# Kernel optimization log

Hardware: AMD Instinct MI355X
Metric: run time of the kernel (lower is better)

The kernel has to match this reference:

```python
"""Hybrid parallel-head-group decoder layer (Hymba-style integration).

Each layer:
  h   = RMSNorm(x)
  p   = h @ w_in  (one combined projection; columns partitioned among head groups)
  A   = sliding-window GQA (window 128) + learned per-head sinks + shared T5 relative bias, QK-norm
  B   = forgetting attention (FoX): softmax logits + cumulative log forget-gate bias, QK-norm
  x   = x + concat(A, B) @ w_out
  x   = x + PEER(RMSNorm(x))   (product-key retrieval over n_keys^2 single-neuron experts)

Input x: (BATCH, SEQ, D_MODEL) float32. Output: (BATCH, SEQ, D_MODEL).
"""
import math
import jax, jax.numpy as jnp
from jax import lax

D_MODEL = 1024
BATCH = 4
SEQ = 4096
DEPTH = 1

HEAD_DIM = 64
N_SWA_HEADS = 8
N_SWA_KV_HEADS = 2
SWA_GROUP = N_SWA_HEADS // N_SWA_KV_HEADS
N_FOX_HEADS = 8
MIX_WIDTH = (N_SWA_HEADS + N_FOX_HEADS) * HEAD_DIM
WINDOW = 128
BLOCK = 128
N_BUCKETS = 32
MAX_DISTANCE = 128
N_KEYS = 128
N_EXPERTS = N_KEYS * N_KEYS
PEER_HEADS = 8
PEER_TOPK = 16
D_KEY = 256
D_HALF = D_KEY // 2
PEER_CHUNK = 128
EPS = 1e-6
NEG = -1e30

Q_A = N_SWA_HEADS * HEAD_DIM
KV_A = N_SWA_KV_HEADS * HEAD_DIM
QKV_B = N_FOX_HEADS * HEAD_DIM
SPLITS = [Q_A, Q_A + KV_A, Q_A + 2 * KV_A, Q_A + 2 * KV_A + QKV_B,
          Q_A + 2 * KV_A + 2 * QKV_B, Q_A + 2 * KV_A + 3 * QKV_B]
IN_WIDTH = Q_A + 2 * KV_A + 3 * QKV_B + N_FOX_HEADS


def rms_norm(x, g):
    xf = x.astype(jnp.float32)
    y = xf * lax.rsqrt(jnp.mean(xf * xf, axis=-1, keepdims=True) + EPS)
    return (y * g.astype(jnp.float32)).astype(x.dtype)


def t5_bucket(d):
    """Causal T5 bucket of distance d = t - s (int32, >= 0 where used)."""
    n = jnp.maximum(d, 0)
    max_exact = N_BUCKETS // 2
    nf = jnp.maximum(n, 1).astype(jnp.float32)
    large = max_exact + (jnp.log(nf / max_exact) / math.log(MAX_DISTANCE / max_exact)
                         * (N_BUCKETS - max_exact)).astype(jnp.int32)
    large = jnp.minimum(large, N_BUCKETS - 1)
    return jnp.where(n < max_exact, n, large)


def swa_attention(q, k, v, sinks, rel_bias):
    """q: (B,S,Hq,dh); k,v: (B,S,Hkv,dh); sinks: (Hq,); rel_bias: (N_BUCKETS,Hq)."""
    B, S = q.shape[0], q.shape[1]
    nb = S // BLOCK
    qb = q.reshape(B, nb, BLOCK, N_SWA_KV_HEADS, SWA_GROUP, HEAD_DIM)

    def band(t):
        tp = jnp.pad(t, ((0, 0), (BLOCK, 0), (0, 0), (0, 0)))
        tb = tp.reshape(B, nb + 1, BLOCK, N_SWA_KV_HEADS, HEAD_DIM)
        return jnp.concatenate([tb[:, :-1], tb[:, 1:]], axis=2)

    kb, vb = band(k), band(v)
    logits = jnp.einsum('bnqhgd,bnchd->bnhgqc', qb, kb).astype(jnp.float32) * (HEAD_DIM ** -0.5)
    qi = jnp.arange(BLOCK)[:, None]
    ci = jnp.arange(2 * BLOCK)[None, :]
    dist = qi + BLOCK - ci
    in_band = (dist >= 0) & (dist < WINDOW)
    bias = rel_bias.astype(jnp.float32)[t5_bucket(dist)]
    bias = bias.transpose(2, 0, 1).reshape(N_SWA_KV_HEADS, SWA_GROUP, BLOCK, 2 * BLOCK)
    key_pos = jnp.arange(nb)[:, None] * BLOCK - BLOCK + ci
    valid = in_band[None] & (key_pos >= 0)[:, None, :]
    logits = jnp.where(valid[None, :, None, None], logits + bias, NEG)
    sink = jnp.broadcast_to(sinks.astype(jnp.float32).reshape(N_SWA_KV_HEADS, SWA_GROUP, 1, 1),
                            logits.shape[:-1] + (1,))
    probs = jax.nn.softmax(jnp.concatenate([logits, sink], axis=-1), axis=-1)[..., :-1]
    out = jnp.einsum('bnhgqc,bnchd->bnqhgd', probs.astype(v.dtype), vb)
    return out.reshape(B, S, N_SWA_HEADS * HEAD_DIM)


def fox_attention(q, k, v, log_f):
    """q,k,v: (B,S,H,dh); log_f: (B,S,H) float32 log forget gates."""
    B, S = q.shape[0], q.shape[1]
    nb = S // BLOCK
    F = jnp.cumsum(log_f, axis=1).transpose(0, 2, 1)
    qb = q.reshape(B, nb, BLOCK, N_FOX_HEADS, HEAD_DIM).transpose(1, 0, 2, 3, 4)
    Fq = F.reshape(B, N_FOX_HEADS, nb, BLOCK).transpose(2, 0, 1, 3)
    kpos = jnp.arange(S)

    def one_block(args):
        i, qi, fq = args
        logits = jnp.einsum('bqhd,bkhd->bhqk', qi, k).astype(jnp.float32) * (HEAD_DIM ** -0.5)
        logits = logits + fq[..., None] - F[:, :, None, :]
        qpos = i * BLOCK + jnp.arange(BLOCK)
        causal = kpos[None, :] <= qpos[:, None]
        probs = jax.nn.softmax(jnp.where(causal, logits, NEG), axis=-1)
        return jnp.einsum('bhqk,bkhd->bqhd', probs.astype(v.dtype), v)

    out = lax.map(one_block, (jnp.arange(nb), qb, Fq))
    return out.transpose(1, 0, 2, 3, 4).reshape(B, S, N_FOX_HEADS * HEAD_DIM)


def peer_ffn(x, w_query, sub_keys1, sub_keys2, expert_u, expert_v):
    """x: (B,S,D); product-key retrieval of single-neuron experts."""
    B, S, D = x.shape
    xt = x.reshape((B * S) // PEER_CHUNK, PEER_CHUNK, D)

    def chunk(xc):
        qv = (xc @ w_query).reshape(PEER_CHUNK, PEER_HEADS, 2, D_HALF)
        s1 = jnp.einsum('thd,nd->thn', qv[:, :, 0], sub_keys1).astype(jnp.float32)
        s2 = jnp.einsum('thd,nd->thn', qv[:, :, 1], sub_keys2).astype(jnp.float32)
        v1, i1 = lax.top_k(s1, PEER_TOPK)
        v2, i2 = lax.top_k(s2, PEER_TOPK)
        cand_s = (v1[..., :, None] + v2[..., None, :]).reshape(PEER_CHUNK, PEER_HEADS, PEER_TOPK * PEER_TOPK)
        cand_i = (i1[..., :, None] * N_KEYS + i2[..., None, :]).reshape(PEER_CHUNK, PEER_HEADS, PEER_TOPK * PEER_TOPK)
        top_s, pos = lax.top_k(cand_s, PEER_TOPK)
        eidx = jnp.take_along_axis(cand_i, pos, axis=-1)
        g = jax.nn.softmax(top_s, axis=-1)
        pre = jnp.einsum('td,thkd->thk', xc, expert_u[eidx]).astype(jnp.float32)
        coef = (g * jax.nn.gelu(pre, approximate=False)).astype(xc.dtype)
        return jnp.einsum('thk,thkd->td', coef, expert_v[eidx])

    return lax.map(chunk, xt).reshape(B, S, D)


def setup_inputs(seed: int = 0) -> dict:
    key = jax.random.key(seed)
    ks = jax.random.split(key, 20)
    f32 = jnp.float32
    nrm = lambda k, shape, s: (jax.random.normal(k, shape, f32) * s).astype(f32)
    gain = lambda k, shape: (1.0 + 0.02 * jax.random.normal(k, shape, f32)).astype(f32)
    return {
        "x": nrm(ks[0], (BATCH, SEQ, D_MODEL), 1.0),
        "rel_bias": nrm(ks[1], (N_BUCKETS, N_SWA_HEADS), 0.5),
        "norm_mix": gain(ks[2], (DEPTH, D_MODEL)),
        "w_in": nrm(ks[3], (DEPTH, D_MODEL, IN_WIDTH), D_MODEL ** -0.5),
        "q_norm_a": gain(ks[4], (DEPTH, HEAD_DIM)),
        "k_norm_a": gain(ks[5], (DEPTH, HEAD_DIM)),
        "q_norm_b": gain(ks[6], (DEPTH, HEAD_DIM)),
        "k_norm_b": gain(ks[7], (DEPTH, HEAD_DIM)),
        "b_forget": jax.random.uniform(ks[8], (DEPTH, N_FOX_HEADS), f32, 1.0, 5.0),
        "sinks": nrm(ks[9], (DEPTH, N_SWA_HEADS), 0.5),
        "w_out": nrm(ks[10], (DEPTH, MIX_WIDTH, D_MODEL), MIX_WIDTH ** -0.5),
        "norm_ffn": gain(ks[11], (DEPTH, D_MODEL)),
        "w_query": nrm(ks[12], (DEPTH, D_MODEL, PEER_HEADS * D_KEY), D_MODEL ** -0.5),
        "sub_keys1": nrm(ks[13], (DEPTH, N_KEYS, D_HALF), D_HALF ** -0.5),
        "sub_keys2": nrm(ks[14], (DEPTH, N_KEYS, D_HALF), D_HALF ** -0.5),
        "expert_u": nrm(ks[15], (DEPTH, N_EXPERTS, D_MODEL), D_MODEL ** -0.5),
        "expert_v": nrm(ks[16], (DEPTH, N_EXPERTS, D_MODEL), (PEER_HEADS * PEER_TOPK) ** -0.5),
    }


def reference(x, rel_bias, norm_mix, w_in, q_norm_a, k_norm_a, q_norm_b, k_norm_b, b_forget,
              sinks, w_out, norm_ffn, w_query, sub_keys1, sub_keys2, expert_u, expert_v):
    B, S = x.shape[0], x.shape[1]
    for l in range(DEPTH):
        h = rms_norm(x, norm_mix[l])
        proj = h @ w_in[l]
        qa, ka, va, qb, kb, vb, fb = jnp.split(proj, SPLITS, axis=-1)
        qa = rms_norm(qa.reshape(B, S, N_SWA_HEADS, HEAD_DIM), q_norm_a[l])
        ka = rms_norm(ka.reshape(B, S, N_SWA_KV_HEADS, HEAD_DIM), k_norm_a[l])
        va = va.reshape(B, S, N_SWA_KV_HEADS, HEAD_DIM)
        qb = rms_norm(qb.reshape(B, S, N_FOX_HEADS, HEAD_DIM), q_norm_b[l])
        kb = rms_norm(kb.reshape(B, S, N_FOX_HEADS, HEAD_DIM), k_norm_b[l])
        vb = vb.reshape(B, S, N_FOX_HEADS, HEAD_DIM)
        log_f = jax.nn.log_sigmoid(fb.astype(jnp.float32) + b_forget[l].astype(jnp.float32))
        mix = jnp.concatenate([swa_attention(qa, ka, va, sinks[l], rel_bias),
                               fox_attention(qb, kb, vb, log_f)], axis=-1)
        x = x + mix @ w_out[l]
        x = x + peer_ffn(rms_norm(x, norm_ffn[l]), w_query[l], sub_keys1[l], sub_keys2[l],
                         expert_u[l], expert_v[l])
    return x
```

## Files before the change

kernel.hip:

```cpp
#include <hip/hip_runtime.h>
#include <cstdint>
#include <cstdio>
namespace pg8 {
#define PG8_LAS __attribute__((address_space(3)))
typedef unsigned short bf16_t;
typedef short bf16x8 __attribute__((ext_vector_type(8)));
typedef float f32x4 __attribute__((ext_vector_type(4)));
typedef unsigned u32x4 __attribute__((ext_vector_type(4)));
constexpr int BM = 256, BK = 64, HALF = 128, HTB = HALF * BK * 2  , STAGE_BYTES = 8 * HTB, NXCD = 8, WGM = 8;

__host__ __device__ __forceinline__ int lds_byte(int r, int c) { const int st = (r >> 4) * 2 + (c >> 5), rr = r & 15, cc = c & 31, ob = rr * 64 + cc * 2; return st * 1024 + (ob ^ (((ob >> 9) & 1) << 5)); }
__host__ __device__ __forceinline__ void stage_rc(int b, int& R, int& C) { const int st = b / 1024, sb = b % 1024, swz = sb ^ (((sb >> 9) & 1) << 5); R = (st >> 1) * 16 + swz / 64; C = (st & 1) * 32 + (swz % 64) / 2; }
__host__ __device__ __forceinline__ int perm32(int rho) { const int n = rho >> 4, i = rho & 15; return 8 * (i >> 2) + 4 * n + (i & 3); }

struct Unit { int pm, pn; };
struct Gemm { const bf16_t* A; const bf16_t* Bt; int M, N, K; };

struct StaticOrder {
    int nM, nN, nwg, G, c;
    __host__ __device__ void init(int M, int N, int G_, int c_) { nM = M / BM; nN = N / BM; nwg = nM * nN; G = G_; c = c_; }
    __host__ __device__ bool next(int i, Unit& u) const {
        const long L = (long)i * G + c; if (L >= nwg) return false;
        int wgid = (int)L; { const int q = nwg / NXCD, r = nwg % NXCD, xcd = wgid % NXCD, off = wgid / NXCD; wgid = (xcd < r ? xcd * (q + 1) : r * (q + 1) + (xcd - r) * q) + off; }
        const int nig = WGM * nN, gid = wgid / nig, fm = gid * WGM, gsz = (nM - fm) < WGM ? (nM - fm) : WGM;
        u.pm = fm + ((wgid % nig) % gsz); u.pn = (wgid % nig) / gsz; return true;
    }
    __device__ __forceinline__ void a_ready(const Unit&) const {}
    __device__ __forceinline__ void done(const Unit&) const {}
};

__device__ __forceinline__ unsigned cvt_pk_bf16(float lo, float hi) { unsigned r; asm volatile("v_cvt_pk_bf16_f32 %0, %1, %2" : "=v"(r) : "v"(lo), "v"(hi)); return r; }
typedef float f32x2 __attribute__((ext_vector_type(2)));
template <class Epi, class Sched, bool ALIGN_EPI = false, bool SP2 = false>
__device__ __forceinline__ void gemm_phase(PG8_LAS unsigned char* lds, const Gemm g, const Sched& S, const Epi& E) {
    int tid_ = threadIdx.x; asm volatile("" : "+v"(tid_));
    const int tid = tid_, wid = __builtin_amdgcn_readfirstlane(tid >> 6), lane = tid & 63, wr = wid >> 2, wc = wid & 3, fr = lane & 15, fq = lane >> 4;
    const int K = g.K, nt = K / BK;
    unsigned voffA[2], voffB[2];
#pragma unroll
    for (int i = 0; i < 2; ++i) { int R, C; stage_rc(tid * 16 + i * 8192, R, C); const int Rb = Epi::PERM ? ((R & ~31) + perm32(R & 31)) : R;
        voffA[i] = (unsigned)(R * K + C) * 2u; voffB[i] = (unsigned)(Rb * K + C) * 2u; }
    const size_t kstep = (size_t)(BK * 2);
    const size_t hstep = (size_t)HALF * K * 2;
    const size_t tstep = 2 * hstep;
    const unsigned ldsw = (unsigned)wid * 1024u;
    const int aoff = lds_byte(wr * 64 + fr, fq * 8), boff = lds_byte(wc * 32 + fr, fq * 8);
#define PG8_SA(b, h) (((b) * 2 + (h)) * HTB)
#define PG8_SB(b, h) ((4 + (b) * 2 + (h)) * HTB)
#define PG8_STAGE(bufoff, gbase, voff) do { _Pragma("unroll") for (int _i = 0; _i < 2; ++_i) \
        __builtin_amdgcn_global_load_lds((const unsigned*)((const char*)(gbase) + (voff)[_i]), (PG8_LAS unsigned*)(lds + (bufoff) + ldsw + _i * 8192), 16, 0, 0); } while (0)
#define PG8_LDA(dst, b, h) do { _Pragma("unroll") for (int m = 0; m < 4; ++m) _Pragma("unroll") for (int k = 0; k < 2; ++k) dst[m][k] = *(const PG8_LAS bf16x8*)(lds + PG8_SA(b, h) + aoff + m * 2048 + k * 1024); } while (0)
#define PG8_LDB(dst, b, h) do { _Pragma("unroll") for (int n = 0; n < 2; ++n) _Pragma("unroll") for (int k = 0; k < 2; ++k) dst[n][k] = *(const PG8_LAS bf16x8*)(lds + PG8_SB(b, h) + boff + n * 2048 + k * 1024); } while (0)
#define PG8_MMA(ai, bj, At, Bt) do { __builtin_amdgcn_s_setprio(1); _Pragma("unroll") for (int m = 0; m < 4; ++m) _Pragma("unroll") for (int n = 0; n < 2; ++n) _Pragma("unroll") for (int k = 0; k < 2; ++k) \
        acc[ai][bj][m][n] = __builtin_amdgcn_mfma_f32_16x16x32_bf16(Bt[n][k], At[m][k], acc[ai][bj][m][n], 0, 0, 0); __builtin_amdgcn_s_setprio(0); } while (0)
#define PG8_WAIT_V(n) asm volatile("s_waitcnt vmcnt(" #n ")" ::: "memory")
#define PG8_WAIT_L(n) asm volatile("s_waitcnt lgkmcnt(" #n ")" ::: "memory")
#define PG8_BAR __builtin_amdgcn_s_barrier()
#define PG8_SCHED __builtin_amdgcn_sched_barrier(0)
    Unit cur, nxt; int ui = 0;
    if (!S.next(0, cur)) return;
    f32x4 acc[2][2][4][2];
#pragma unroll
    for (int a = 0; a < 2; ++a)
#pragma unroll
        for (int b = 0; b < 2; ++b)
#pragma unroll
            for (int m = 0; m < 4; ++m)
#pragma unroll
                for (int n = 0; n < 2; ++n) acc[a][b][m][n] = (f32x4){0.f, 0.f, 0.f, 0.f};
    bf16x8 At[4][2], B0[2][2], B1[2][2];
    const char* cA = (const char*)g.A + (size_t)cur.pm * tstep; const char* cB = (const char*)g.Bt + (size_t)cur.pn * tstep;
    S.a_ready(cur);
    if constexpr (SP2) {
        PG8_STAGE(PG8_SB(0, 0), cB, voffB); PG8_STAGE(PG8_SB(0, 1), cB + hstep, voffB); PG8_STAGE(PG8_SA(0, 0), cA, voffA); PG8_STAGE(PG8_SA(0, 1), cA + hstep, voffA);
        if (wr == 1) PG8_BAR;
        PG8_WAIT_V(2); PG8_BAR;
        PG8_STAGE(PG8_SB(1, 0), cB + kstep, voffB); PG8_STAGE(PG8_SA(1, 0), cA + kstep, voffA); PG8_STAGE(PG8_SB(1, 1), cB + hstep + kstep, voffB);
        PG8_WAIT_V(6); PG8_BAR;
    } else {
        PG8_STAGE(PG8_SB(0, 0), cB, voffB); PG8_STAGE(PG8_SA(0, 0), cA, voffA); PG8_STAGE(PG8_SB(0, 1), cB + hstep, voffB); PG8_STAGE(PG8_SA(0, 1), cA + hstep, voffA);
        if (wr == 1) PG8_BAR;
        PG8_WAIT_V(4); PG8_BAR;
        PG8_STAGE(PG8_SB(1, 0), cB + kstep, voffB); PG8_STAGE(PG8_SA(1, 0), cA + kstep, voffA); PG8_STAGE(PG8_SB(1, 1), cB + hstep + kstep, voffB);
        PG8_WAIT_V(6); PG8_BAR;
    }
    for (;;) {
        const bool has_next = S.next(ui + 1, nxt);
        const char* nA = has_next ? (const char*)g.A + (size_t)nxt.pm * tstep : cA; const char* nB = has_next ? (const char*)g.Bt + (size_t)nxt.pn * tstep : cB;
        for (int t = 0; t < nt; t += 2) {
            const bool last = (t == nt - 2);
            const char* a1 = cA + (size_t)(t + 1) * kstep;
            const char* a2 = last ? nA : cA + (size_t)(t + 2) * kstep; const char* b2 = last ? nB : cB + (size_t)(t + 2) * kstep;
            const char* a3 = a2 + kstep; const char* b3 = b2 + kstep;
            if (last && has_next) S.a_ready(nxt);
            if constexpr (SP2) {
            PG8_LDB(B0, 0, 0); PG8_LDB(B1, 0, 1); PG8_SCHED; PG8_LDA(At, 0, 0); PG8_STAGE(PG8_SA(1, 1), a1 + hstep, voffA);
            PG8_WAIT_V(8); PG8_WAIT_L(0); PG8_BAR; PG8_MMA(0, 0, At, B0); PG8_MMA(0, 1, At, B1); PG8_BAR; PG8_SCHED;
            PG8_LDA(At, 0, 1); PG8_STAGE(PG8_SB(0, 0), b2, voffB); PG8_STAGE(PG8_SB(0, 1), b2 + hstep, voffB); PG8_STAGE(PG8_SA(0, 0), a2, voffA);
            PG8_WAIT_V(8); PG8_WAIT_L(0); PG8_BAR; PG8_MMA(1, 0, At, B0); PG8_MMA(1, 1, At, B1); PG8_BAR; PG8_SCHED;
            PG8_LDB(B0, 1, 0); PG8_LDB(B1, 1, 1); PG8_SCHED; PG8_LDA(At, 1, 0); PG8_STAGE(PG8_SA(0, 1), a2 + hstep, voffA);
            PG8_WAIT_V(8); PG8_WAIT_L(0); PG8_BAR; PG8_MMA(0, 0, At, B0); PG8_MMA(0, 1, At, B1); PG8_BAR; PG8_SCHED;
            PG8_LDA(At, 1, 1); PG8_STAGE(PG8_SB(1, 0), b3, voffB); PG8_STAGE(PG8_SB(1, 1), b3 + hstep, voffB); PG8_STAGE(PG8_SA(1, 0), a3, voffA);
            PG8_WAIT_V(8); PG8_WAIT_L(0); PG8_BAR; PG8_MMA(1, 0, At, B0); PG8_MMA(1, 1, At, B1); PG8_BAR; PG8_SCHED;
            } else {
            PG8_LDB(B0, 0, 0); PG8_SCHED; PG8_LDA(At, 0, 0); PG8_STAGE(PG8_SA(1, 1), a1 + hstep, voffA);
            PG8_WAIT_L(8); PG8_BAR; PG8_WAIT_L(0); PG8_MMA(0, 0, At, B0); PG8_BAR; PG8_SCHED;
            PG8_LDB(B1, 0, 1); PG8_STAGE(PG8_SB(0, 0), b2, voffB);
            PG8_BAR; PG8_WAIT_L(0); PG8_MMA(0, 1, At, B1); PG8_BAR;
            PG8_LDA(At, 0, 1); PG8_STAGE(PG8_SA(0, 0), a2, voffA);
            PG8_BAR; PG8_WAIT_L(0); PG8_MMA(1, 0, At, B0); PG8_BAR; PG8_SCHED;
            PG8_STAGE(PG8_SB(0, 1), b2 + hstep, voffB);
            PG8_WAIT_V(6); PG8_BAR; PG8_MMA(1, 1, At, B1); PG8_BAR;
            PG8_LDB(B0, 1, 0); PG8_SCHED; PG8_LDA(At, 1, 0); PG8_STAGE(PG8_SA(0, 1), a2 + hstep, voffA);
            PG8_WAIT_L(8); PG8_BAR; PG8_WAIT_L(0); PG8_MMA(0, 0, At, B0); PG8_BAR; PG8_SCHED;
            PG8_LDB(B1, 1, 1); PG8_STAGE(PG8_SB(1, 0), b3, voffB);
            PG8_BAR; PG8_WAIT_L(0); PG8_MMA(0, 1, At, B1); PG8_BAR;
            PG8_LDA(At, 1, 1); PG8_STAGE(PG8_SA(1, 0), a3, voffA);
            PG8_BAR; PG8_WAIT_L(0); PG8_MMA(1, 0, At, B0); PG8_BAR; PG8_SCHED;
            PG8_STAGE(PG8_SB(1, 1), b3 + hstep, voffB);
            PG8_WAIT_V(6); PG8_BAR; PG8_MMA(1, 1, At, B1); PG8_BAR;
            }
        }
        if constexpr (ALIGN_EPI) { if (wr == 0) PG8_BAR; }
        if constexpr (!Epi::AFTER_DRAIN) { E(acc, cur, wr, wc, fr, fq); S.done(cur); }
        if (!has_next) break;
#pragma unroll
        for (int a = 0; a < 2; ++a)
#pragma unroll
            for (int b = 0; b < 2; ++b)
#pragma unroll
                for (int m = 0; m < 4; ++m)
#pragma unroll
                    for (int n = 0; n < 2; ++n) acc[a][b][m][n] = (f32x4){0.f, 0.f, 0.f, 0.f};
        cur = nxt; cA = nA; cB = nB; ++ui;
        if constexpr (ALIGN_EPI) { if (wr == 1) PG8_BAR; }
    }
    PG8_WAIT_V(0);
    if constexpr (!ALIGN_EPI) { if (wr == 0) PG8_BAR; }
    PG8_BAR;
    if constexpr (Epi::AFTER_DRAIN) { E.fused(acc, cur, wr, wc, fr, fq, lds, wid, lane); S.done(cur); }
#undef PG8_SA
#undef PG8_SB
#undef PG8_STAGE
#undef PG8_LDA
#undef PG8_LDB
#undef PG8_MMA
#undef PG8_WAIT_V
#undef PG8_WAIT_L
#undef PG8_BAR
#undef PG8_SCHED
}
}
namespace mk {
using pg8::bf16_t; using pg8::f32x4; using pg8::u32x4; using pg8::Unit; using pg8::cvt_pk_bf16;
typedef unsigned u32x2 __attribute__((ext_vector_type(2)));
#define LAS __attribute__((address_space(3)))
constexpr int D = 1024, BATCH = 4, SEQ = 4096, M = BATCH * SEQ;
constexpr int INW = 2312, NQKV = 2304, NQ = 2048, NEXP = 16384;
constexpr float EPS = 1e-6f, LOG2E = 1.4426950408889634f, C2 = 0.125f * LOG2E;
constexpr size_t MiB = 1u << 20;
constexpr size_t WS_CTL = 0, WS_WTIN = 1 * MiB, WS_WTOUT = 6 * MiB, WS_WTQ = 8 * MiB, WS_SK = 12 * MiB, WS_LOGF = 13 * MiB, WS_F2 = 13 * MiB + 512 * 1024, WS_SSQ = 14 * MiB,
                 WS_EIDX = 16 * MiB, WS_GATE = 24 * MiB, WS_XN = 32 * MiB, WS_QA = 64 * MiB, WS_KA = 80 * MiB, WS_VA = 84 * MiB, WS_QB = 88 * MiB, WS_KB = 104 * MiB, WS_VB = 120 * MiB,
                 WS_MIX = 136 * MiB, WS_QV = 64 * MiB, WS_EU8 = 168 * MiB, WS_EV8 = 184 * MiB, WS_X1 = 192 * MiB, WS_COEF = 136 * MiB, WS_CSUM = 144 * MiB, WS_SU = 15 * MiB, WS_SV = 15 * MiB + 65536, WS_RR = 15 * MiB + 131072;

__device__ __constant__ unsigned char T5B[128] = {0, 1, 2, 3, 4, 5, 6, 7, 8, 9, 10, 11, 12, 13, 14, 15, 16, 16, 16, 17, 17, 18, 18, 18, 19, 19, 19, 20, 20, 20, 20, 21, 21, 21, 21, 22, 22, 22, 22, 22, 23, 23, 23, 23, 23, 23, 24, 24, 24, 24, 24, 24, 25, 25, 25, 25, 25, 25, 25, 26, 26, 26, 26, 26, 26, 26, 26, 27, 27, 27, 27, 27, 27, 27, 27, 27, 27, 28, 28, 28, 28, 28, 28, 28, 28, 28, 28, 29, 29, 29, 29, 29, 29, 29, 29, 29, 29, 29, 29, 30, 30, 30, 30, 30, 30, 30, 30, 30, 30, 30, 30, 30, 30, 31, 31, 31, 31, 31, 31, 31, 31, 31, 31, 31, 31, 31, 31, 31};

__device__ __forceinline__ float wave_sum(float v) {
#pragma unroll
    for (int o = 1; o < 64; o <<= 1) v += __shfl_xor(v, o);
    return v;
}
__device__ __forceinline__ float bf_lo(unsigned w) { return __uint_as_float(w << 16); }
__device__ __forceinline__ float bf_hi(unsigned w) { return __uint_as_float(w & 0xffff0000u); }

struct EpiQKV {
    static constexpr bool PERM = true, AFTER_DRAIN = false;
    bf16_t *QA, *KA, *VA, *QB, *KB, *VB; const float *gqa, *gka, *gqb, *gkb; const float* rr;
    __device__ __forceinline__ void operator()(const f32x4 (&acc)[2][2][4][2], const Unit& u, int wr, int wc, int fr, int fq) const {
        const int s = u.pn * 4 + wc;
        bf16_t* dst; int pitch; const float* g; float sc = 1.f;
        if (s < 8) { dst = QA + 64 * s; pitch = 512; g = gqa; sc = C2; }
        else if (s < 10) { dst = KA + 64 * (s - 8); pitch = 128; g = gka; }
        else if (s < 12) { dst = VA + 64 * (s - 10); pitch = 128; g = nullptr; }
        else if (s < 20) { dst = QB + 64 * (s - 12); pitch = 512; g = gqb; sc = C2; }
        else if (s < 28) { dst = KB + 64 * (s - 20); pitch = 512; g = gkb; }
        else { dst = VB + 64 * (s - 28); pitch = 512; g = nullptr; }
        f32x4 gv[2][2];
#pragma unroll
        for (int bj = 0; bj < 2; ++bj)
#pragma unroll
            for (int n = 0; n < 2; ++n) gv[bj][n] = g ? *(const f32x4*)(g + 32 * bj + 8 * fq + 4 * n) * sc : (f32x4){1.f, 1.f, 1.f, 1.f};
        const int row0 = u.pm * 256 + wr * 64 + fr;
        float rw[2][4];
#pragma unroll
        for (int ai = 0; ai < 2; ++ai)
#pragma unroll
            for (int m = 0; m < 4; ++m) rw[ai][m] = rr[row0 + ai * 128 + m * 16];
#pragma unroll
        for (int ai = 0; ai < 2; ++ai)
#pragma unroll
            for (int m = 0; m < 4; ++m) {
                float ss = 0.f;
#pragma unroll
                for (int bj = 0; bj < 2; ++bj)
#pragma unroll
                    for (int n = 0; n < 2; ++n) { const f32x4 v = acc[ai][bj][m][n]; ss += (v[0] * v[0] + v[1] * v[1]) + (v[2] * v[2] + v[3] * v[3]); }
                ss += __shfl_xor(ss, 16); ss += __shfl_xor(ss, 32);
                const float rx = rw[ai][m]; const float rs = g ? rsqrtf(ss * (rx * rx) * (1.f / 64.f) + EPS) * rx : rx;
                bf16_t* rowp = dst + (size_t)(row0 + ai * 128 + m * 16) * pitch + 8 * fq;
#pragma unroll
                for (int bj = 0; bj < 2; ++bj) {
                    const f32x4 v0 = acc[ai][bj][m][0] * rs * gv[bj][0], v1 = acc[ai][bj][m][1] * rs * gv[bj][1];
                    u32x4 w; w.x = cvt_pk_bf16(v0[0], v0[1]); w.y = cvt_pk_bf16(v0[2], v0[3]); w.z = cvt_pk_bf16(v1[0], v1[1]); w.w = cvt_pk_bf16(v1[2], v1[3]);
                    *(u32x4*)(rowp + 32 * bj) = w;
                }
            }
    }
};
struct EpiOut {
    static constexpr bool PERM = false, AFTER_DRAIN = false;
    bf16_t* ap; float* ssq;
    __device__ __forceinline__ void operator()(const f32x4 (&acc)[2][2][4][2], const Unit& u, int wr, int wc, int fr, int fq) const {
        const int col0 = u.pn * 256 + wc * 32 + 4 * fq;
        const int row0 = u.pm * 256 + wr * 64 + fr;
#pragma unroll
        for (int ai = 0; ai < 2; ++ai) {
            u32x2 xc[4][2][2];
#pragma unroll
            for (int m = 0; m < 4; ++m)
#pragma unroll
                for (int bj = 0; bj < 2; ++bj)
#pragma unroll
                    for (int n = 0; n < 2; ++n) xc[m][bj][n] = *(const u32x2*)(ap + (size_t)(row0 + ai * 128 + m * 16) * D + col0 + bj * 128 + n * 16);
            __builtin_amdgcn_sched_barrier(0);
#pragma unroll
            for (int m = 0; m < 4; ++m) {
                const int row = row0 + ai * 128 + m * 16; const size_t off = (size_t)row * D + col0; float ss = 0.f;
#pragma unroll
                for (int bj = 0; bj < 2; ++bj)
#pragma unroll
                    for (int n = 0; n < 2; ++n) {
                        const size_t o2 = off + bj * 128 + n * 16;
                        const u32x2 xw = xc[m][bj][n]; const f32x4 v = acc[ai][bj][m][n] + (f32x4){bf_lo(xw.x), bf_hi(xw.x), bf_lo(xw.y), bf_hi(xw.y)};
                        ss += (v[0] * v[0] + v[1] * v[1]) + (v[2] * v[2] + v[3] * v[3]);
                        u32x2 w; w.x = cvt_pk_bf16(v[0], v[1]); w.y = cvt_pk_bf16(v[2], v[3]);
                        *(u32x2*)(ap + o2) = w;
                    }
                ss += __shfl_xor(ss, 16); ss += __shfl_xor(ss, 32);
                if (fq == 0) ssq[(size_t)row * 16 + u.pn * 4 + wc] = ss;
            }
        }
    }
};
struct EpiQV {
    static constexpr bool PERM = true, AFTER_DRAIN = false;
    bf16_t* qv; const float* ssq;
    __device__ __forceinline__ void operator()(const f32x4 (&acc)[2][2][4][2], const Unit& u, int wr, int wc, int fr, int fq) const {
        const int row0 = u.pm * 256 + wr * 64 + fr, col0 = u.pn * 256 + wc * 32 + 8 * fq;
#pragma unroll
        for (int ai = 0; ai < 2; ++ai)
#pragma unroll
            for (int m = 0; m < 4; ++m) {
                const int row = row0 + ai * 128 + m * 16;
                const f32x4* sp = (const f32x4*)(ssq + (size_t)row * 16);
                const f32x4 s0 = sp[0], s1 = sp[1], s2 = sp[2], s3 = sp[3];
                const float tot = ((s0[0] + s0[1]) + (s0[2] + s0[3])) + ((s1[0] + s1[1]) + (s1[2] + s1[3])) + ((s2[0] + s2[1]) + (s2[2] + s2[3])) + ((s3[0] + s3[1]) + (s3[2] + s3[3]));
                const float rs = rsqrtf(tot * (1.f / D) + EPS);
                bf16_t* rowp = qv + (size_t)row * NQ + col0;
#pragma unroll
                for (int bj = 0; bj < 2; ++bj) {
                    const f32x4 v0 = acc[ai][bj][m][0] * rs, v1 = acc[ai][bj][m][1] * rs;
                    u32x4 w; w.x = cvt_pk_bf16(v0[0], v0[1]); w.y = cvt_pk_bf16(v0[2], v0[3]); w.z = cvt_pk_bf16(v1[0], v1[1]); w.w = cvt_pk_bf16(v1[2], v1[3]);
                    *(u32x4*)(rowp + 128 * bj) = w;
                }
            }
    }
};

__device__ __forceinline__ int rowmap_in(int n0) { const int s = n0 >> 6, bj = (n0 >> 5) & 1; return 256 * (s >> 2) + 128 * bj + 32 * (s & 3); }
template <bool MAPIN, bool SCALE = false  >
__device__ __forceinline__ void p0_transpose_item(const float* __restrict__ W, int ldw, int K, int nblk, bf16_t* __restrict__ WT, LAS float* scr, int item, int lane, const float* __restrict__ rsc = nullptr) {
    const int kb = item / nblk, nb = item % nblk, k0 = 64 * kb, n0 = 32 * nb;
    const int r0 = MAPIN ? rowmap_in(n0) : n0;
#pragma unroll 8
    for (int i = 0; i < 32; ++i) { const int kk = 2 * i + (lane >> 5); scr[kk * 33 + (lane & 31)] = W[(size_t)(k0 + kk) * ldw + n0 + (lane & 31)] * (SCALE ? rsc[k0 + kk] : 1.f); }
    asm volatile("s_waitcnt lgkmcnt(0)" ::: "memory");
    const int c = lane & 7;
#pragma unroll
    for (int j = 0; j < 4; ++j) { const int n = (lane >> 3) + 8 * j; const LAS float* s = scr + (8 * c) * 33 + n;
        u32x4 o; o.x = cvt_pk_bf16(s[0 * 33], s[1 * 33]); o.y = cvt_pk_bf16(s[2 * 33], s[3 * 33]); o.z = cvt_pk_bf16(s[4 * 33], s[5 * 33]); o.w = cvt_pk_bf16(s[6 * 33], s[7 * 33]);
        *(u32x4*)(WT + (size_t)(r0 + n) * K + k0 + 8 * c) = o; }
    asm volatile("s_waitcnt lgkmcnt(0)" ::: "memory");
}
__device__ __forceinline__ void p0_keyfold_item(const float* __restrict__ wq, const float* __restrict__ sk1, const float* __restrict__ sk2, const float* __restrict__ g, bf16_t* __restrict__ WT, int item, int lane) {
    typedef short bf16x8s_ __attribute__((ext_vector_type(8)));
    typedef float f32x16_ __attribute__((ext_vector_type(16)));
    const int tile = item & 3, k0 = 32 * ((item >> 2) & 31), hh2 = item >> 7, tl = lane & 31, dg = lane >> 5;
    const float* sp = ((hh2 & 1) ? sk2 : sk1) + (size_t)(32 * tile + tl) * 128 + dg * 8;
    const float* wrow = wq + (size_t)(k0 + tl) * NQ + hh2 * 128 + dg * 8;
    const float gk = g[k0 + tl];
    f32x4 a0[8], a1[8], b0[8], b1[8];
#pragma unroll
    for (int ds = 0; ds < 8; ++ds) { b0[ds] = *(const f32x4*)(wrow + ds * 16); b1[ds] = *(const f32x4*)(wrow + ds * 16 + 4); a0[ds] = *(const f32x4*)(sp + ds * 16); a1[ds] = *(const f32x4*)(sp + ds * 16 + 4); }
    f32x16_ acc;
#pragma unroll
    for (int r = 0; r < 16; ++r) acc[r] = 0.f;
#pragma unroll
    for (int ds = 0; ds < 8; ++ds) {
        const f32x4 p0 = b0[ds] * gk, p1 = b1[ds] * gk;
        const u32x4 bw = {cvt_pk_bf16(p0[0], p0[1]), cvt_pk_bf16(p0[2], p0[3]), cvt_pk_bf16(p1[0], p1[1]), cvt_pk_bf16(p1[2], p1[3])};
        const u32x4 aw = {cvt_pk_bf16(a0[ds][0], a0[ds][1]), cvt_pk_bf16(a0[ds][2], a0[ds][3]), cvt_pk_bf16(a1[ds][0], a1[ds][1]), cvt_pk_bf16(a1[ds][2], a1[ds][3])};
        acc = __builtin_amdgcn_mfma_f32_32x32x16_bf16(__builtin_bit_cast(bf16x8s_, aw), __builtin_bit_cast(bf16x8s_, bw), acc, 0, 0, 0);
    }
    const int odd = tl & 1;
#pragma unroll
    for (int r = 0; r < 16; r += 2) {
        const float own0 = acc[r], own1 = acc[r + 1];
        const float recv = __shfl_xor(odd ? own0 : own1, 1);
        const int n = 32 * tile + ((r + odd) & 3) + 8 * ((r + odd) >> 2) + 4 * dg;
        const unsigned w = odd ? cvt_pk_bf16(recv, own1) : cvt_pk_bf16(own0, recv);
        *(unsigned*)(WT + (size_t)(hh2 * 128 + n) * D + k0 + (tl & ~1)) = w;
    }
}
__device__ __forceinline__ void p0_convert(const float* __restrict__ src, bf16_t* __restrict__ dst, size_t n8, int gw, int NGW, int lane) {
    for (size_t i = (size_t)gw * 64 + lane; i < n8; i += (size_t)NGW * 64) {
        const f32x4 a = ((const f32x4*)src)[2 * i], b = ((const f32x4*)src)[2 * i + 1];
        u32x4 w; w.x = cvt_pk_bf16(a[0], a[1]); w.y = cvt_pk_bf16(a[2], a[3]); w.z = cvt_pk_bf16(b[0], b[1]); w.w = cvt_pk_bf16(b[2], b[3]);
        ((u32x4*)dst)[i] = w;
    }
}
__device__ __forceinline__ void p0_rows(const float* __restrict__ x, const float* __restrict__ g, const float* __restrict__ w_in, const float* __restrict__ bforget, bf16_t* __restrict__ XN, float* __restrict__ RR, float* __restrict__ logf, int gw, int NGW, int lane) {
    f32x4 wa[16], wb[16];
#pragma unroll
    for (int jj = 0; jj < 4; ++jj)
#pragma unroll
        for (int e = 0; e < 4; ++e) { const f32x4* wp = (const f32x4*)(w_in + (size_t)(256 * jj + 4 * lane + e) * INW + NQKV); wa[jj * 4 + e] = wp[0]; wb[jj * 4 + e] = wp[1]; }
    const float bl = bforget[lane & 7];
#pragma unroll 1
    for (int rowb = gw; rowb < M; rowb += 4 * NGW) {
        f32x4 v4[4][4];
#pragma unroll
        for (int r = 0; r < 4; ++r) { const int row = rowb + r * NGW < M ? rowb + r * NGW : rowb; const f32x4* xr = (const f32x4*)(x + (size_t)row * D);
#pragma unroll
            for (int jj = 0; jj < 4; ++jj) v4[r][jj] = __builtin_nontemporal_load(xr + lane + 64 * jj); }
#pragma unroll
        for (int r = 0; r < 4; ++r) {
            const int row = rowb + r * NGW;
            if (row < M) {
                float s = 0.f;
#pragma unroll
                for (int jj = 0; jj < 4; ++jj) { const f32x4 v = v4[r][jj]; s += (v[0] * v[0] + v[1] * v[1]) + (v[2] * v[2] + v[3] * v[3]); }
                s = wave_sum(s);
                const float rs = rsqrtf(s * (1.f / D) + EPS);
                f32x4 pa = {0.f, 0.f, 0.f, 0.f}, pb = {0.f, 0.f, 0.f, 0.f};
#pragma unroll
                for (int jj = 0; jj < 4; ++jj) {
                    const f32x4 v = v4[r][jj]; const f32x4 h = v * rs * ((const f32x4*)g)[lane + 64 * jj];
                    u32x2 w; w.x = cvt_pk_bf16(v[0], v[1]); w.y = cvt_pk_bf16(v[2], v[3]);
                    *(u32x2*)(XN + (size_t)row * D + 256 * jj + 4 * lane) = w;
#pragma unroll
                    for (int e = 0; e < 4; ++e) { pa += wa[jj * 4 + e] * h[e]; pb += wb[jj * 4 + e] * h[e]; }
                }
                float z = 0.f;
#pragma unroll
                for (int j = 0; j < 4; ++j) { const float sa = wave_sum(pa[j]), sb = wave_sum(pb[j]); if (lane == j) z = sa; if (lane == 4 + j) z = sb; }
                if (lane == 8) RR[row] = rs;
                if (lane < 8) { z += bl; logf[(size_t)row * 8 + lane] = fminf(z, 0.f) - log1pf(expf(-fabsf(z))); }
            }
        }
    }
}
__device__ __forceinline__ void p1_cumsum(int bh, LAS float* part, const float* __restrict__ logf, float* __restrict__ F2) {
    const int b = bh >> 3, h = bh & 7, tid = threadIdx.x, lane = tid & 63, wv = tid >> 6;
    float v[8]; float s = 0.f;
#pragma unroll
    for (int i = 0; i < 8; ++i) { s += logf[((size_t)b * SEQ + tid * 8 + i) * 8 + h]; v[i] = s; }
    float inc = s;
#pragma unroll
    for (int o = 1; o < 64; o <<= 1) { const float t = __shfl_up(inc, o); if (lane >= o) inc += t; }
    if (lane == 63) part[wv] = inc;
    __syncthreads();
    float base = inc - s;
    for (int w = 0; w < wv; ++w) base += part[w];
#pragma unroll
    for (int i = 0; i < 8; ++i) F2[(size_t)bh * SEQ + tid * 8 + i] = (base + v[i]) * LOG2E;
    __syncthreads();
}
__device__ __forceinline__ float wave_max(float v) {
#pragma unroll
    for (int o = 1; o < 64; o <<= 1) v = fmaxf(v, __shfl_xor(v, o));
    return v;
}
template <int SIGNED  >
__device__ __forceinline__ void p0_quant4_rows(const float* __restrict__ T, unsigned char* __restrict__ T4, float* __restrict__ SC, int gw, int NGW, int lane) {
    for (int row = gw; row < NEXP; row += NGW) {
        const f32x4* tr = (const f32x4*)(T + (size_t)row * D + 16 * lane);
        f32x4 v[4]; float ss = 0.f;
#pragma unroll
        for (int j = 0; j < 4; ++j) { v[j] = __builtin_nontemporal_load(tr + j); ss += (v[j][0] * v[j][0] + v[j][1] * v[j][1]) + (v[j][2] * v[j][2] + v[j][3] * v[j][3]); }
        ss = wave_sum(ss);
        const float s = fmaxf(0.3352f * sqrtf(ss * (1.f / D)), 1e-30f), inv = 1.f / s;
        u32x2 w;
#pragma unroll
        for (int j2 = 0; j2 < 2; ++j2) {
            unsigned p = 0;
#pragma unroll
            for (int e = 0; e < 4; ++e) {
                const int lo = ((int)fminf(fmaxf(floorf(v[2 * j2][e] * inv), -8.f), 7.f) + (SIGNED == 1 ? 0 : 8)) & 15, hi = (int)fminf(fmaxf(floorf(v[2 * j2 + 1][e] * inv), -8.f), 7.f) & 15;
                p |= ((unsigned)lo | ((unsigned)hi << 4)) << (8 * e);
            }
            w[j2] = p;
        }
        *(u32x2*)(T4 + (size_t)row * 512 + 8 * lane) = w;
        if (lane == 0) SC[row] = s;
    }
}

__device__ __forceinline__ int row16_sum_i(int v) {
    v += __builtin_amdgcn_update_dpp(0, v, 0xB1, 0xf, 0xf, false);
    v += __builtin_amdgcn_update_dpp(0, v, 0x4E, 0xf, 0xf, false);
    v += __builtin_amdgcn_update_dpp(0, v, 0x141, 0xf, 0xf, false);
    v += __builtin_amdgcn_update_dpp(0, v, 0x140, 0xf, 0xf, false);
    return v;
}
typedef int i32x4 __attribute__((ext_vector_type(4)));
typedef float f32x2 __attribute__((ext_vector_type(2)));
__device__ __forceinline__ float ub(unsigned w, int k) { return (float)((w >> (8 * k)) & 0xffu); }

constexpr int GQ_DOT = 0, GQ_TOKC = 4096, GQ_PKL = 4352, GQ_UN = 5376, GQ_H2Q = GQ_UN, GQ_UIMG = GQ_UN + 8192, GQ_VIMG = GQ_UN, GQ_WAVE = 17920;
constexpr int GQ_UROW = 68, GQ_VROW = 36;
static_assert(GQ_UIMG + 16 * GQ_UROW * 4 <= GQ_WAVE && GQ_VIMG + 64 * GQ_VROW * 4 <= GQ_WAVE && 8 * GQ_WAVE <= 147440, "gather LDS");
#define GT_DPP(v, ctrl) __uint_as_float((unsigned)__builtin_amdgcn_update_dpp(0, (int)__float_as_uint(v), ctrl, 0xf, 0xf, false))
__device__ __forceinline__ float wave_max_u(float v) {
    v = fmaxf(v, GT_DPP(v, 0xB1)); v = fmaxf(v, GT_DPP(v, 0x4E)); v = fmaxf(v, GT_DPP(v, 0x141)); v = fmaxf(v, GT_DPP(v, 0x140));
    const int iv = (int)__float_as_uint(v);
    const float a = __uint_as_float((unsigned)__builtin_amdgcn_readlane(iv, 0)), b = __uint_as_float((unsigned)__builtin_amdgcn_readlane(iv, 16)), c = __uint_as_float((unsigned)__builtin_amdgcn_readlane(iv, 32)), d = __uint_as_float((unsigned)__builtin_amdgcn_readlane(iv, 48));
    return fmaxf(fmaxf(a, b), fmaxf(c, d));
}
__device__ __forceinline__ int wave_sum_iu(int v) { v = row16_sum_i(v); return (__builtin_amdgcn_readlane(v, 0) + __builtin_amdgcn_readlane(v, 16)) + (__builtin_amdgcn_readlane(v, 32) + __builtin_amdgcn_readlane(v, 48)); }

template <class Bar>
__device__ __forceinline__ void gather_chunked(const bf16_t* __restrict__ ap, const float* __restrict__ ssq, const float* __restrict__ gffn, const int* __restrict__ eidx, const float* __restrict__ gate,
                                               const unsigned char* __restrict__ EU4, const unsigned char* __restrict__ EV4, const float* __restrict__ SU, const float* __restrict__ SV,
                                               float* __restrict__ out, LAS unsigned char* wl, int tfirst, int tstep, int tstride, int ntb  , int lane, const Bar& bar) {
    const int g8 = lane >> 3, pc = lane & 7, g84 = 4 * g8;
    const unsigned pc16 = (unsigned)pc * 16u;
    LAS int* DOT = (LAS int*)(wl + GQ_DOT); LAS float* TOKC = (LAS float*)(wl + GQ_TOKC); LAS unsigned* PKL = (LAS unsigned*)(wl + GQ_PKL);
    LAS unsigned char* H2Q = wl + GQ_H2Q; LAS int* UIMG = (LAS int*)(wl + GQ_UIMG); LAS int* VIMG = (LAS int*)(wl + GQ_VIMG);
#pragma unroll 1
    for (int tb = 0; tb < ntb; ++tb) {
        const int t0 = tfirst + tb * tstep;
        int ntok = 0; if (t0 < M) { ntok = (M - t0 + tstride - 1) / tstride; ntok = ntok > 8 ? 8 : ntok; }
#pragma unroll 1
        for (int i = 0; i < ntok; ++i) {
            const int t = t0 + i * tstride;
            float rs;
            { const f32x4* sp = (const f32x4*)(ssq + (size_t)t * 16); const f32x4 a = sp[0], b = sp[1], c = sp[2], d = sp[3];
              const float tot = ((a[0] + a[1]) + (a[2] + a[3])) + ((b[0] + b[1]) + (b[2] + b[3])) + ((c[0] + c[1]) + (c[2] + c[3])) + ((d[0] + d[1]) + (d[2] + d[3]));
              rs = rsqrtf(tot * (1.f / D) + EPS); }
            const u32x4* hp = (const u32x4*)(ap + (size_t)t * D + 16 * lane); const u32x4 w0 = hp[0], w1 = hp[1];
            float h[16];
#pragma unroll
            for (int k = 0; k < 4; ++k) { h[2 * k] = bf_lo(w0[k]); h[2 * k + 1] = bf_hi(w0[k]); h[8 + 2 * k] = bf_lo(w1[k]); h[8 + 2 * k + 1] = bf_hi(w1[k]); }
#pragma unroll
            for (int k = 0; k < 4; ++k) { const f32x4 gk = ((const f32x4*)(gffn + 16 * lane))[k]; h[4 * k] *= gk[0]; h[4 * k + 1] *= gk[1]; h[4 * k + 2] *= gk[2]; h[4 * k + 3] *= gk[3]; }
            float am = 0.f;
#pragma unroll
            for (int k = 0; k < 16; ++k) am = fmaxf(am, fabsf(h[k]));
            am = wave_max_u(am);
            const float hinv = am > 0.f ? 119.f / am : 0.f;
            u32x4 qw; int hs = -128;
#pragma unroll
            for (int d = 0; d < 2; ++d) {
                unsigned u[8];
#pragma unroll
                for (int j = 0; j < 8; ++j) u[j] = __float_as_uint(__builtin_fmaf(h[8 * d + j], hinv, 12582920.f));
                const unsigned ba = __builtin_amdgcn_perm(__builtin_amdgcn_perm(u[3], u[2], 0x0c0c0400u), __builtin_amdgcn_perm(u[1], u[0], 0x0c0c0400u), 0x05040100u);
                const unsigned bb = __builtin_amdgcn_perm(__builtin_amdgcn_perm(u[7], u[6], 0x0c0c0400u), __builtin_amdgcn_perm(u[5], u[4], 0x0c0c0400u), 0x05040100u);
                hs = __builtin_amdgcn_sdot4((int)ba, 0x01010101, hs, false); hs = __builtin_amdgcn_sdot4((int)bb, 0x01010101, hs, false);
                qw[2 * d] = ((ba >> 4) & 0x0f0f0f0fu) | (((bb >> 4) & 0x0f0f0f0fu) << 4);
                qw[2 * d + 1] = ((ba & 0x0f0f0f0fu) ^ 0x08080808u) | (((bb & 0x0f0f0f0fu) ^ 0x08080808u) << 4);
            }
            *(LAS u32x4*)(H2Q + i * 1024 + 16 * lane) = qw;
            hs = wave_sum_iu(hs);
            if (lane == 0) { TOKC[i * 8 + 0] = am * (1.f / 119.f) * rs; TOKC[i * 8 + 1] = (float)hs; }
            DOT[i * 128 + lane] = 0; DOT[i * 128 + 64 + lane] = 0;
        }
        u32x4 r[16];
        {
            const int nit = 4 * ntok;
            int e0 = 0, e1 = 0, en0 = 0, en1 = 0;
            if (ntok > 0) { e0 = eidx[(size_t)t0 * 128 + lane]; e1 = eidx[(size_t)t0 * 128 + 64 + lane]; }
            if (nit > 1) { const int tn = t0 + (1 % ntok) * tstride; en0 = eidx[(size_t)tn * 128 + lane]; en1 = eidx[(size_t)tn * 128 + 64 + lane]; }
            if (nit > 0) {
#pragma unroll
                for (int s_ = 0; s_ < 16; ++s_) { const unsigned e = (unsigned)__builtin_amdgcn_ds_bpermute(g84 + 32 * (s_ & 7), s_ < 8 ? e0 : e1); r[s_] = *(const u32x4*)(EU4 + (e * 512u + pc16)); }
            }
#pragma unroll 1
            for (int n = 0; n < nit; ++n) {
                const int c = n / ntok, i = n - c * ntok;
                const int n1 = n + 1; const bool more = n1 < nit; const int c1 = more ? n1 / ntok : 0;
                int ef0 = 0, ef1 = 0;
                { const int n2 = n + 2; const int i2 = n2 % ntok; const int tn = t0 + i2 * tstride; ef0 = eidx[(size_t)tn * 128 + lane]; ef1 = eidx[(size_t)tn * 128 + 64 + lane]; }
                int hq[8];
                { const LAS i32x4* hp = (const LAS i32x4*)(H2Q + i * 1024 + 256 * c + 32 * pc); const i32x4 a = hp[0], b = hp[1];
                  hq[0] = a[0]; hq[1] = a[1]; hq[2] = a[2]; hq[3] = a[3]; hq[4] = b[0]; hq[5] = b[1]; hq[6] = b[2]; hq[7] = b[3]; }
                const unsigned noff = (unsigned)c1 * 128u + pc16;
                unsigned enx = (unsigned)__builtin_amdgcn_ds_bpermute(g84, en0);
#pragma unroll
                for (int s_ = 0; s_ < 16; ++s_) {
                    const unsigned ecur = enx;
                    if (s_ + 1 < 16) enx = (unsigned)__builtin_amdgcn_ds_bpermute(g84 + 32 * ((s_ + 1) & 7), (s_ + 1) < 8 ? en0 : en1);
                    int ah, al;
                    { const int w = (int)r[s_][0]; asm("v_dot8_i32_i4 %0, %1, %2, 0" : "=v"(ah) : "v"(w), "v"(hq[0])); asm("v_dot8_i32_i4 %0, %1, %2, 0" : "=v"(al) : "v"(w), "v"(hq[1])); }
#pragma unroll
                    for (int q = 1; q < 4; ++q) { const int w = (int)r[s_][q]; ah = __builtin_amdgcn_sdot8(w, hq[2 * q], ah, false); al = __builtin_amdgcn_sdot8(w, hq[2 * q + 1], al, false); }
                    UIMG[s_ * GQ_UROW + lane] = 16 * ah + al;
                    r[s_] = *(const u32x4*)(EU4 + (ecur * 512u + noff));
                    __builtin_amdgcn_sched_barrier(0);
                }
                { const LAS int* rp = UIMG + (lane >> 3) * GQ_UROW + 8 * (lane & 7);
                  const i32x4 a0 = *(const LAS i32x4*)(rp), a1 = *(const LAS i32x4*)(rp + 4), b0 = *(const LAS i32x4*)(rp + 8 * GQ_UROW), b1 = *(const LAS i32x4*)(rp + 8 * GQ_UROW + 4);
                  DOT[i * 128 + lane] += ((a0[0] + a0[1]) + (a0[2] + a0[3])) + ((a1[0] + a1[1]) + (a1[2] + a1[3]));
                  DOT[i * 128 + 64 + lane] += ((b0[0] + b0[1]) + (b0[2] + b0[3])) + ((b1[0] + b1[1]) + (b1[2] + b1[3])); }
                en0 = ef0; en1 = ef1;
            }
        }
#pragma unroll 1
        for (int i = 0; i < ntok; ++i) {
            const int t = t0 + i * tstride;
            const int e0 = eidx[(size_t)t * 128 + lane], e1 = eidx[(size_t)t * 128 + 64 + lane];
            const float g0 = gate[(size_t)t * 128 + lane], g1 = gate[(size_t)t * 128 + 64 + lane];
            const float su0 = SU[e0], su1 = SU[e1], sv0 = SV[e0], sv1 = SV[e1];
            const float sh = TOKC[i * 8 + 0], hoff = 0.5f * TOKC[i * 8 + 1];
            const float p0 = ((float)DOT[i * 128 + lane] + hoff) * su0 * sh, p1 = ((float)DOT[i * 128 + 64 + lane] + hoff) * su1 * sh;
            const float c0 = g0 * 0.5f * p0 * (1.f + erff(p0 * 0.70710678118654752f)) * sv0, c1 = g1 * 0.5f * p1 * (1.f + erff(p1 * 0.70710678118654752f)) * sv1;
            const float cmax = wave_max_u(fmaxf(fabsf(c0), fabsf(c1)));
            const float cinv = cmax > 0.f ? 127.f / cmax : 0.f;
            const int cq0 = __float2int_rn(c0 * cinv), cq1 = __float2int_rn(c1 * cinv);
            const int csq = wave_sum_iu(cq0 + cq1);
            unsigned pk = 0;
            { const int G = (lane >> 3) & 3, gl = lane & 7;
#pragma unroll
              for (int m = 0; m < 4; ++m) { const int slot = 32 * G + gl + 8 * m; const int a = __builtin_amdgcn_ds_bpermute(4 * (slot & 63), cq0), b = __builtin_amdgcn_ds_bpermute(4 * (slot & 63), cq1);
                  pk |= ((unsigned)(G < 2 ? a : b) & 0xffu) << (8 * m); } }
            if (lane < 32) PKL[i * 32 + lane] = pk;
            if (lane == 0) { TOKC[i * 8 + 2] = cmax * (1.f / 127.f); TOKC[i * 8 + 3] = (float)csq; }
        }
        {
            const int nit = 4 * ntok;
            int e0 = 0, e1 = 0, en0 = 0, en1 = 0;
            if (ntok > 0) { e0 = eidx[(size_t)t0 * 128 + lane]; e1 = eidx[(size_t)t0 * 128 + 64 + lane]; }
            if (nit > 1) { const int tn = t0 + (1 % ntok) * tstride; en0 = eidx[(size_t)tn * 128 + lane]; en1 = eidx[(size_t)tn * 128 + 64 + lane]; }
            if (nit > 0) {
#pragma unroll
                for (int s_ = 0; s_ < 16; ++s_) { const unsigned e = (unsigned)__builtin_amdgcn_ds_bpermute(g84 + 32 * (s_ & 7), s_ < 8 ? e0 : e1); r[s_] = *(const u32x4*)(EV4 + (e * 512u + pc16)); }
            }
#pragma unroll 1
            for (int n = 0; n < nit; ++n) {
                const int c = n / ntok, i = n - c * ntok;
                const int n1 = n + 1; const bool more = n1 < nit; const int c1 = more ? n1 / ntok : 0;
                const int t = t0 + i * tstride;
                int ef0 = 0, ef1 = 0;
                { const int n2 = n + 2; const int i2 = n2 % ntok; const int tn = t0 + i2 * tstride; ef0 = eidx[(size_t)tn * 128 + lane]; ef1 = eidx[(size_t)tn * 128 + 64 + lane]; }
                const u32x2 xrw = *(const u32x2*)(ap + (size_t)t * D + 256 * c + 4 * lane); const f32x4 xres = {bf_lo(xrw.x), bf_hi(xrw.x), bf_lo(xrw.y), bf_hi(xrw.y)};
                const unsigned noff = (unsigned)c1 * 128u + pc16;
                int accl[16], accf[16];
#pragma unroll
                for (int G = 0; G < 4; ++G) {
                    const int cp = (int)PKL[i * 32 + 8 * G + g8];
                    unsigned en[4];
#pragma unroll
                    for (int m = 0; m < 4; ++m) { const int s_ = 4 * G + m; en[m] = (unsigned)__builtin_amdgcn_ds_bpermute(g84 + 32 * (s_ & 7), s_ < 8 ? en0 : en1); }
#pragma unroll
                    for (int q = 0; q < 4; ++q) {
                        const unsigned x0 = r[4 * G][q], x1_ = r[4 * G + 1][q], x2 = r[4 * G + 2][q], x3 = r[4 * G + 3][q];
                        const unsigned t0_ = __builtin_amdgcn_perm(x1_, x0, 0x05010400u), t1_ = __builtin_amdgcn_perm(x1_, x0, 0x07030602u);
                        const unsigned t2_ = __builtin_amdgcn_perm(x3, x2, 0x05010400u), t3_ = __builtin_amdgcn_perm(x3, x2, 0x07030602u);
                        unsigned y[4];
                        y[0] = __builtin_amdgcn_perm(t2_, t0_, 0x05040100u); y[1] = __builtin_amdgcn_perm(t2_, t0_, 0x07060302u);
                        y[2] = __builtin_amdgcn_perm(t3_, t1_, 0x05040100u); y[3] = __builtin_amdgcn_perm(t3_, t1_, 0x07060302u);
#pragma unroll
                        for (int cI = 0; cI < 4; ++cI) {
                            const int yl = (int)(y[cI] & 0x0f0f0f0fu), yf = (int)y[cI];
                            if (G == 0) { asm("v_dot4_i32_i8 %0, %1, %2, 0" : "=v"(accl[4 * q + cI]) : "v"(yl), "v"(cp)); asm("v_dot4_i32_i8 %0, %1, %2, 0" : "=v"(accf[4 * q + cI]) : "v"(yf), "v"(cp)); }
                            else { accl[4 * q + cI] = __builtin_amdgcn_sdot4(yl, cp, accl[4 * q + cI], false); accf[4 * q + cI] = __builtin_amdgcn_sdot4(yf, cp, accf[4 * q + cI], false); }
                        }
                    }
#pragma unroll
                    for (int m = 0; m < 4; ++m) r[4 * G + m] = *(const u32x4*)(EV4 + (en[m] * 512u + noff));
                    __builtin_amdgcn_sched_barrier(0);
                }
#pragma unroll
                for (int q = 0; q < 4; ++q) {
                    *(LAS i32x4*)(VIMG + lane * GQ_VROW + 8 * q) = (i32x4){accl[4 * q], accl[4 * q + 1], accl[4 * q + 2], accl[4 * q + 3]};
                    *(LAS i32x4*)(VIMG + lane * GQ_VROW + 8 * q + 4) = (i32x4){accf[4 * q] - accl[4 * q], accf[4 * q + 1] - accl[4 * q + 1], accf[4 * q + 2] - accl[4 * q + 2], accf[4 * q + 3] - accl[4 * q + 3]};
                }
                i32x4 sm = {0, 0, 0, 0};
#pragma unroll
                for (int gl = 0; gl < 8; ++gl) sm += *(const LAS i32x4*)(VIMG + (8 * gl + (lane >> 3)) * GQ_VROW + 4 * (lane & 7));
                const float csc0 = TOKC[i * 8 + 2], csc = (lane & 1) ? csc0 * 0.0625f : csc0, off = ((lane & 1) ? 0.5f : -7.5f) * csc0 * TOKC[i * 8 + 3];
                f32x4 o; o[0] = xres[0] + (float)sm[0] * csc + off; o[1] = xres[1] + (float)sm[1] * csc + off; o[2] = xres[2] + (float)sm[2] * csc + off; o[3] = xres[3] + (float)sm[3] * csc + off;
                *(f32x4*)(out + (size_t)t * D + 256 * c + 4 * lane) = o;
                en0 = ef0; en1 = ef1;
            }
        }
    }
}
#define CE(a, b) do { const float _h = __builtin_fmaxf(a, b), _l = __builtin_fminf(a, b); a = _h; b = _l; } while (0)
#define SORT16(K, B) do { \
    CE(K[(B)+0], K[(B)+1]); CE(K[(B)+2], K[(B)+3]); CE(K[(B)+0], K[(B)+2]); CE(K[(B)+1], K[(B)+3]); \
    CE(K[(B)+1], K[(B)+2]); CE(K[(B)+4], K[(B)+5]); CE(K[(B)+6], K[(B)+7]); CE(K[(B)+4], K[(B)+6]); \
    CE(K[(B)+5], K[(B)+7]); CE(K[(B)+5], K[(B)+6]); CE(K[(B)+0], K[(B)+4]); CE(K[(B)+2], K[(B)+6]); \
    CE(K[(B)+2], K[(B)+4]); CE(K[(B)+1], K[(B)+5]); CE(K[(B)+3], K[(B)+7]); CE(K[(B)+3], K[(B)+5]); \
    CE(K[(B)+1], K[(B)+2]); CE(K[(B)+3], K[(B)+4]); CE(K[(B)+5], K[(B)+6]); CE(K[(B)+8], K[(B)+9]); \
    CE(K[(B)+10], K[(B)+11]); CE(K[(B)+8], K[(B)+10]); CE(K[(B)+9], K[(B)+11]); CE(K[(B)+9], K[(B)+10]); \
    CE(K[(B)+12], K[(B)+13]); CE(K[(B)+14], K[(B)+15]); CE(K[(B)+12], K[(B)+14]); CE(K[(B)+13], K[(B)+15]); \
    CE(K[(B)+13], K[(B)+14]); CE(K[(B)+8], K[(B)+12]); CE(K[(B)+10], K[(B)+14]); CE(K[(B)+10], K[(B)+12]); \
    CE(K[(B)+9], K[(B)+13]); CE(K[(B)+11], K[(B)+15]); CE(K[(B)+11], K[(B)+13]); CE(K[(B)+9], K[(B)+10]); \
    CE(K[(B)+11], K[(B)+12]); CE(K[(B)+13], K[(B)+14]); CE(K[(B)+0], K[(B)+8]); CE(K[(B)+4], K[(B)+12]); \
    CE(K[(B)+4], K[(B)+8]); CE(K[(B)+2], K[(B)+10]); CE(K[(B)+6], K[(B)+14]); CE(K[(B)+6], K[(B)+10]); \
    CE(K[(B)+2], K[(B)+4]); CE(K[(B)+6], K[(B)+8]); CE(K[(B)+10], K[(B)+12]); CE(K[(B)+1], K[(B)+9]); \
    CE(K[(B)+5], K[(B)+13]); CE(K[(B)+5], K[(B)+9]); CE(K[(B)+3], K[(B)+11]); CE(K[(B)+7], K[(B)+15]); \
    CE(K[(B)+7], K[(B)+11]); CE(K[(B)+3], K[(B)+5]); CE(K[(B)+7], K[(B)+9]); CE(K[(B)+11], K[(B)+13]); \
    CE(K[(B)+1], K[(B)+2]); CE(K[(B)+3], K[(B)+4]); CE(K[(B)+5], K[(B)+6]); CE(K[(B)+7], K[(B)+8]); \
    CE(K[(B)+9], K[(B)+10]); CE(K[(B)+11], K[(B)+12]); CE(K[(B)+13], K[(B)+14]); \
} while (0)
#define BMERGE16(K, B) do { \
    CE(K[(B)+0], K[(B)+8]); CE(K[(B)+1], K[(B)+9]); CE(K[(B)+2], K[(B)+10]); CE(K[(B)+3], K[(B)+11]); \
    CE(K[(B)+4], K[(B)+12]); CE(K[(B)+5], K[(B)+13]); CE(K[(B)+6], K[(B)+14]); CE(K[(B)+7], K[(B)+15]); \
    CE(K[(B)+0], K[(B)+4]); CE(K[(B)+1], K[(B)+5]); CE(K[(B)+2], K[(B)+6]); CE(K[(B)+3], K[(B)+7]); \
    CE(K[(B)+8], K[(B)+12]); CE(K[(B)+9], K[(B)+13]); CE(K[(B)+10], K[(B)+14]); CE(K[(B)+11], K[(B)+15]); \
    CE(K[(B)+0], K[(B)+2]); CE(K[(B)+1], K[(B)+3]); CE(K[(B)+4], K[(B)+6]); CE(K[(B)+5], K[(B)+7]); \
    CE(K[(B)+8], K[(B)+10]); CE(K[(B)+9], K[(B)+11]); CE(K[(B)+12], K[(B)+14]); CE(K[(B)+13], K[(B)+15]); \
    CE(K[(B)+0], K[(B)+1]); CE(K[(B)+2], K[(B)+3]); CE(K[(B)+4], K[(B)+5]); CE(K[(B)+6], K[(B)+7]); \
    CE(K[(B)+8], K[(B)+9]); CE(K[(B)+10], K[(B)+11]); CE(K[(B)+12], K[(B)+13]); CE(K[(B)+14], K[(B)+15]); \
} while (0)
typedef short bf16x8s __attribute__((ext_vector_type(8)));
typedef float f32x16 __attribute__((ext_vector_type(16)));
constexpr int TK_LUT_OFF = 0, TK_LDS_END = TK_LUT_OFF + 8 * 8192;
__device__ __forceinline__ void top16_of_64(float (&k)[64]) {
    SORT16(k, 0); SORT16(k, 16); SORT16(k, 32); SORT16(k, 48);
#pragma unroll
    for (int i = 0; i < 16; ++i) { k[i] = __builtin_fmaxf(k[i], k[31 - i]); k[32 + i] = __builtin_fmaxf(k[32 + i], k[63 - i]); }
    BMERGE16(k, 0); BMERGE16(k, 32);
#pragma unroll
    for (int i = 0; i < 16; ++i) k[i] = __builtin_fmaxf(k[i], k[47 - i]);
    BMERGE16(k, 0);
}
__device__ __forceinline__ float ctag(float s, unsigned code) { return __uint_as_float((__float_as_uint(s) & 0xffffff00u) | code); }
__device__ __forceinline__ void topk_load(u32x4 (&w)[8], const bf16_t* __restrict__ srow  ) {
#pragma unroll
    for (int i = 0; i < 8; ++i) w[i] = ((const u32x4*)srow)[i];
}
__device__ __forceinline__ void topk_half(float (&v)[16], u32x4 (&w)[8], const bf16_t* __restrict__ nxt, unsigned hx  ) {
    float k[64];
#pragma unroll
    for (int i = 0; i < 8; ++i)
#pragma unroll
        for (int q = 0; q < 4; ++q) { const unsigned x = w[i][q]; k[8 * i + 2 * q] = __uint_as_float((x << 16) | (unsigned)(8 * i + 2 * q)); k[8 * i + 2 * q + 1] = __uint_as_float((x & 0xffff0000u) | (unsigned)(8 * i + 2 * q + 1)); }
    if (nxt) topk_load(w, nxt);
    top16_of_64(k);
    float r0[16], r1[16];
#pragma unroll
    for (int i = 0; i < 16; ++i) { const unsigned ki = __float_as_uint(k[i]) | hx; const auto rr = __builtin_amdgcn_permlane32_swap(ki, ki, false, false); r0[i] = __uint_as_float(rr[0]); r1[i] = __uint_as_float(rr[1]); }
#pragma unroll
    for (int i = 0; i < 16; ++i) v[i] = __builtin_fmaxf(r0[i], r1[15 - i]);
    BMERGE16(v, 0);
}
__device__ __forceinline__ void topk_task(int tg, int hp, const bf16_t* __restrict__ qv  , LAS unsigned* lut, int* __restrict__ eidx, float* __restrict__ gate, int lane) {
    const int tl = lane & 31, hh = lane >> 5, t = tg * 32 + tl;
    const unsigned hx = (unsigned)hh << 6;
    float v1[16], v2[16];
    {
        const bf16_t* qrow = qv + (size_t)t * NQ + (2 * hp) * 256 + 64 * hh;
        float a[16], b_[16];
        u32x4 wa[8], wb[8];
        topk_load(wa, qrow); topk_load(wb, qrow + 256);
        topk_half(a, wa, qrow + 128, hx);
        __builtin_amdgcn_sched_barrier(0);
        topk_half(b_, wb, qrow + 384, hx);
#pragma unroll
        for (int i = 0; i < 16; ++i) v1[i] = hh ? b_[i] : a[i];
        __builtin_amdgcn_sched_barrier(0);
        topk_half(a, wa, nullptr, hx);
        __builtin_amdgcn_sched_barrier(0);
        topk_half(b_, wb, nullptr, hx);
#pragma unroll
        for (int i = 0; i < 16; ++i) v2[i] = hh ? b_[i] : a[i];
        __builtin_amdgcn_sched_barrier(0);
    }
    const int h = 2 * hp + hh;
    float f1[16], f2[16];
#pragma unroll
    for (int i = 0; i < 16; ++i) {
        const unsigned b1 = __float_as_uint(v1[i]), b2 = __float_as_uint(v2[i]);
        f1[i] = __uint_as_float(b1 & 0xffffff80u); f2[i] = __uint_as_float(b2 & 0xffffff80u);
        lut[i * 64 + lane] = (b1 & 127u) << 7; lut[(16 + i) * 64 + lane] = b2 & 127u;
    }
    float cand[64];
    cand[0] = ctag(f1[0] + f2[0], 255u);
    cand[1] = ctag(f1[0] + f2[1], 254u);
    cand[2] = ctag(f1[0] + f2[2], 253u);
    cand[3] = ctag(f1[0] + f2[3], 252u);
    cand[4] = ctag(f1[0] + f2[4], 251u);
    cand[5] = ctag(f1[0] + f2[5], 250u);
    cand[6] = ctag(f1[0] + f2[6], 249u);
    cand[7] = ctag(f1[0] + f2[7], 248u);
    cand[8] = ctag(f1[0] + f2[8], 247u);
    cand[9] = ctag(f1[0] + f2[9], 246u);
    cand[10] = ctag(f1[0] + f2[10], 245u);
    cand[11] = ctag(f1[0] + f2[11], 244u);
    cand[12] = ctag(f1[0] + f2[12], 243u);
    cand[13] = ctag(f1[0] + f2[13], 242u);
    cand[14] = ctag(f1[0] + f2[14], 241u);
    cand[15] = ctag(f1[0] + f2[15], 240u);
    cand[16] = ctag(f1[1] + f2[0], 239u);
    cand[17] = ctag(f1[1] + f2[1], 238u);
    cand[18] = ctag(f1[1] + f2[2], 237u);
    cand[19] = ctag(f1[1] + f2[3], 236u);
    cand[20] = ctag(f1[1] + f2[4], 235u);
    cand[21] = ctag(f1[1] + f2[5], 234u);
    cand[22] = ctag(f1[1] + f2[6], 233u);
    cand[23] = ctag(f1[1] + f2[7], 232u);
    cand[24] = ctag(f1[2] + f2[0], 223u);
    cand[25] = ctag(f1[2] + f2[1], 222u);
    cand[26] = ctag(f1[2] + f2[2], 221u);
    cand[27] = ctag(f1[2] + f2[3], 220u);
    cand[28] = ctag(f1[2] + f2[4], 219u);
    cand[29] = ctag(f1[3] + f2[0], 207u);
    cand[30] = ctag(f1[3] + f2[1], 206u);
    cand[31] = ctag(f1[3] + f2[2], 205u);
    cand[32] = ctag(f1[3] + f2[3], 204u);
    cand[33] = ctag(f1[4] + f2[0], 191u);
    cand[34] = ctag(f1[4] + f2[1], 190u);
    cand[35] = ctag(f1[4] + f2[2], 189u);
    cand[36] = ctag(f1[5] + f2[0], 175u);
    cand[37] = ctag(f1[5] + f2[1], 174u);
    cand[38] = ctag(f1[6] + f2[0], 159u);
    cand[39] = ctag(f1[6] + f2[1], 158u);
    cand[40] = ctag(f1[7] + f2[0], 143u);
    cand[41] = ctag(f1[7] + f2[1], 142u);
    cand[42] = ctag(f1[8] + f2[0], 127u);
    cand[43] = ctag(f1[9] + f2[0], 111u);
    cand[44] = ctag(f1[10] + f2[0], 95u);
    cand[45] = ctag(f1[11] + f2[0], 79u);
    cand[46] = ctag(f1[12] + f2[0], 63u);
    cand[47] = ctag(f1[13] + f2[0], 47u);
    cand[48] = ctag(f1[14] + f2[0], 31u);
    cand[49] = ctag(f1[15] + f2[0], 15u);
#pragma unroll
    for (int c = 50; c < 64; ++c) cand[c] = -INFINITY;
    top16_of_64(cand);
    float sc[16]; unsigned ex[16];
#pragma unroll
    for (int w = 0; w < 16; ++w) {
        const unsigned b = __float_as_uint(cand[w]), code = 255u - (b & 255u);
        sc[w] = __uint_as_float(b & 0xffffff00u);
        ex[w] = lut[(code >> 4) * 64 + lane] + lut[(16 + (code & 15u)) * 64 + lane];
    }
    float sum = 0.f; const float mx = sc[0];
#pragma unroll
    for (int w = 0; w < 16; ++w) { sc[w] = __expf(sc[w] - mx); sum += sc[w]; }
    const size_t o = ((size_t)t * 8 + h) * 16;
    const float inv = 1.f / sum;
#pragma unroll
    for (int i = 0; i < 4; ++i) { u32x4 w4 = {ex[4 * i], ex[4 * i + 1], ex[4 * i + 2], ex[4 * i + 3]}; *(u32x4*)(eidx + o + 4 * i) = w4; }
#pragma unroll
    for (int i = 0; i < 4; ++i) { f32x4 g4 = {sc[4 * i] * inv, sc[4 * i + 1] * inv, sc[4 * i + 2] * inv, sc[4 * i + 3] * inv}; *(f32x4*)(gate + o + 4 * i) = g4; }
}

typedef short v4i16_t __attribute__((ext_vector_type(4)));
constexpr int AT_K = 0, AT_V = 16384, AT_FK = 32768, AT_BIAS = AT_FK + 2 * 2048, AT_END = AT_BIAS + 4096,
              AT_FL = 73728, AT_DONE = AT_FL + 16, AT_QW = AT_FL + 48;
constexpr float AT_SKIP = 24.f;
__device__ __forceinline__ int crow(int r, int hh) { return (r & 3) + 8 * (r >> 2) + 4 * hh; }

__device__ __forceinline__ float at_max3(float a, float b, float c) { float r; asm("v_max3_f32 %0, %1, %2, %3" : "=v"(r) : "v"(a), "v"(b), "v"(c)); return r; }
__device__ __forceinline__ unsigned at_bf16(float x) { return cvt_pk_bf16(x, 0.f) & 0xffffu; }
__device__ __forceinline__ unsigned at_split3(float x, unsigned& d0) { const unsigned t1 = at_bf16(x); const float r1 = x - __uint_as_float(t1 << 16); const unsigned t2 = at_bf16(r1); const float r2 = r1 - __uint_as_float(t2 << 16); d0 = t1 | (t2 << 16); return at_bf16(r2); }
__device__ __forceinline__ bf16x8s at_mfrag(float m, int hh) { unsigned d0; const unsigned t3 = at_split3(-m, d0); u32x4 w = {0x3f803f80u, 0x3f80u | (d0 << 16), (d0 >> 16) | (t3 << 16), 0u}; if (hh) w = (u32x4){0u, 0u, 0u, 0u}; return __builtin_bit_cast(bf16x8s, w); }
constexpr float AT_THR = 6.f;
template <int MODE  >
__device__ __forceinline__ void attn_step(f32x16 (&o)[2], float& mhat, float& l, const bf16x8s (&qf)[4], const LAS unsigned char* Kt, const LAS unsigned char* Vt, const LAS unsigned char* AKt, bf16x8s& mfr,
                                          const LAS float* biasrow, int qg, int kv0, int lane, bool diag = false  ) {
    const int tl = lane & 31, hh = lane >> 5;
    const LAS unsigned char* kb = Kt + tl * 128; const int ksw = (tl >> 1) & 7;
    bf16x8s kf[2][4];
#pragma unroll
    for (int kvt = 0; kvt < 2; ++kvt)
#pragma unroll
        for (int ks = 0; ks < 4; ++ks) kf[kvt][ks] = *(const LAS bf16x8s*)(kb + kvt * 4096 + (((2 * ks + hh) ^ ksw) * 16));
    bf16x8s af[2];
    if (MODE < 2) {
#pragma unroll
        for (int kvt = 0; kvt < 2; ++kvt) af[kvt] = *(const LAS bf16x8s*)(AKt + (32 * kvt + tl) * 32 + hh * 16);
    } else {
        u32x4 w = {0u, 0x3f800000u, 0x3f803f80u, 0u}; if (hh) w = (u32x4){0u, 0u, 0u, 0u};
        af[0] = __builtin_bit_cast(bf16x8s, w); af[1] = af[0];
    }
    f32x16 p[2];
    const LAS unsigned char* vb = Vt + (4 * hh + ((lane & 15) >> 2)) * 64 + ((lane >> 4) & 1) * 32 + (lane & 3) * 8;
    bf16x8s vf[2][2][2];
#pragma unroll
    for (int kvt = 0; kvt < 2; ++kvt)
#pragma unroll
        for (int s = 0; s < 2; ++s)
#pragma unroll
            for (int d0 = 0; d0 < 2; ++d0) {
                const v4i16_t lo = __builtin_amdgcn_ds_read_tr16_b64_v4i16((LAS v4i16_t*)(vb + d0 * 4096 + kvt * 2048 + s * 1024));
                const v4i16_t hi = __builtin_amdgcn_ds_read_tr16_b64_v4i16((LAS v4i16_t*)(vb + d0 * 4096 + kvt * 2048 + s * 1024 + 512));
                vf[kvt][s][d0] = (bf16x8s){lo[0], lo[1], lo[2], lo[3], hi[0], hi[1], hi[2], hi[3]};
            }
    __builtin_amdgcn_sched_barrier(0);
#pragma unroll
    for (int kvt = 0; kvt < 2; ++kvt) {
        const f32x16 z = {0.f, 0.f, 0.f, 0.f, 0.f, 0.f, 0.f, 0.f, 0.f, 0.f, 0.f, 0.f, 0.f, 0.f, 0.f, 0.f};
        p[kvt] = __builtin_amdgcn_mfma_f32_32x32x16_bf16(af[kvt], mfr, z, 0, 0, 0);
#pragma unroll
        for (int ks = 0; ks < 4; ++ks) p[kvt] = __builtin_amdgcn_mfma_f32_32x32x16_bf16(kf[kvt][ks], qf[ks], p[kvt], 0, 0, 0);
    }
    if (MODE == 1 || (MODE == 0 && diag)) {
#pragma unroll
        for (int kvt = 0; kvt < 2; ++kvt)
#pragma unroll
            for (int r = 0; r < 16; ++r) { const int kv = kv0 + 32 * kvt + crow(r, hh); p[kvt][r] = (kv > qg) ? -INFINITY : p[kvt][r]; }
    }
    if (MODE == 2) {
        const LAS float* bp = biasrow + (191 - qg + kv0 + 4 * hh);
#pragma unroll
        for (int kvt = 0; kvt < 2; ++kvt)
#pragma unroll
            for (int r = 0; r < 16; ++r) {
                p[kvt][r] += bp[32 * kvt + crow(r, 0)];
            }
    }
    float mx = at_max3(p[0][0], p[1][0], p[0][1]), mx2 = at_max3(p[1][1], p[0][2], p[1][2]);
#pragma unroll
    for (int r = 3; r < 15; r += 2) { mx = at_max3(mx, p[0][r], p[1][r]); mx2 = at_max3(mx2, p[0][r + 1], p[1][r + 1]); }
    mx = at_max3(mx, p[0][15], p[1][15]); mx = __builtin_fmaxf(mx, mx2);
    { const auto rr = __builtin_amdgcn_permlane32_swap(__float_as_uint(mx), __float_as_uint(mx), false, false); mx = __builtin_fmaxf(__uint_as_float(rr[0]), __uint_as_float(rr[1])); }
    if (MODE == 0 && __all(mx < -AT_SKIP)) return;
    if (__any(mx > AT_THR)) {
        const float dl = __builtin_fmaxf(mx, 0.f), f = __builtin_amdgcn_exp2f(-dl);
        mhat += dl; l *= f; mfr = at_mfrag(mhat, hh);
#pragma unroll
        for (int kvt = 0; kvt < 2; ++kvt)
#pragma unroll
            for (int r = 0; r < 16; ++r) p[kvt][r] -= dl;
#pragma unroll
        for (int d0 = 0; d0 < 2; ++d0)
#pragma unroll
            for (int r = 0; r < 16; ++r) o[d0][r] *= f;
    }
    float sum = 0.f;
#pragma unroll
    for (int kvt = 0; kvt < 2; ++kvt)
#pragma unroll
        for (int r = 0; r < 16; ++r) { const float e = __builtin_amdgcn_exp2f(p[kvt][r]); p[kvt][r] = e; sum += e; }
    l += sum;
#pragma unroll
    for (int kvt = 0; kvt < 2; ++kvt)
#pragma unroll
        for (int s = 0; s < 2; ++s) {
            u32x4 pw;
#pragma unroll
            for (int i = 0; i < 4; ++i) pw[i] = cvt_pk_bf16(p[kvt][8 * s + 2 * i], p[kvt][8 * s + 2 * i + 1]);
            const bf16x8s pf = __builtin_bit_cast(bf16x8s, pw);
#pragma unroll
            for (int d0 = 0; d0 < 2; ++d0) o[d0] = __builtin_amdgcn_mfma_f32_32x32x16_bf16(vf[kvt][s][d0], pf, o[d0], 0, 0, 0);
        }
}

template <bool FOX>
__device__ __forceinline__ void attn_unit(LAS unsigned char* ldsl, int b, int hk, int qblk, const bf16_t* __restrict__ Q, const bf16_t* __restrict__ K, const bf16_t* __restrict__ V, int kvpitch,
                                          const float* __restrict__ F2, const float* __restrict__ sinks, bf16_t* __restrict__ MIX, int wave, int lane, unsigned serial, float sbound) {
    const int tid = threadIdx.x, tl = lane & 31, hh = lane >> 5;
    const size_t rowbase = (size_t)b * SEQ;
    int head, qw0, t_begin, t_end, wl;
    if (FOX) { head = hk; qw0 = qblk * 256 + 32 * wave; t_begin = 0; t_end = 4 * qblk + 4; wl = 4 * qblk + (wave >> 1); }
    else { head = hk * 4 + (wave >> 1); qw0 = qblk * 64 + 32 * (wave & 1); t_begin = qblk >= 2 ? qblk - 2 : 0; t_end = qblk + 1; wl = t_end; }
    const int qg = qw0 + tl;
    bf16x8s qf[4];
    { const bf16_t* qp = Q + (rowbase + qg) * 512 + head * 64 + 8 * hh;
#pragma unroll
      for (int ks = 0; ks < 4; ++ks) qf[ks] = *(const bf16x8s*)(qp + 16 * ks); }
    const float* Fr = F2 + ((size_t)b * 8 + head) * SEQ;
    float m, l;
    if (FOX) { m = 0.f; l = 0.f; } else { m = sinks[head] * LOG2E; l = hh == 0 ? 1.f : 0.f; }
    bf16x8s mfr = at_mfrag(m, hh);
    f32x16 o[2];
#pragma unroll
    for (int d0 = 0; d0 < 2; ++d0)
#pragma unroll
        for (int r = 0; r < 16; ++r) o[d0][r] = 0.f;
    const int skv = tid >> 3, sc = tid & 7;
    const bf16_t* kg = K + (rowbase + skv) * kvpitch + hk * 64 + sc * 8;
    const bf16_t* vg = V + (rowbase + skv) * kvpitch + hk * 64 + sc * 8;
    const int kwoff = skv * 128 + ((sc ^ ((skv >> 1) & 7)) * 16), vwoff = (sc >> 2) * 4096 + skv * 64 + (sc & 3) * 16;
    u32x4 kA, vA, kB, vB; float fA = 0.f, fB = 0.f;
#define AT_LOAD(t, KR, VR, FR) do { const int tt_ = (t) > t_begin ? (t) : t_begin; KR = *(const u32x4*)(kg + (size_t)tt_ * 64 * kvpitch); VR = *(const u32x4*)(vg + (size_t)tt_ * 64 * kvpitch); if (FOX) FR = Fr[tt_ * 64 + lane]; } while (0)
#define AT_WRITE(buf, KR, VR, FR) do { *(LAS u32x4*)(ldsl + AT_K + (buf) * 8192 + kwoff) = KR; *(LAS u32x4*)(ldsl + AT_V + (buf) * 8192 + vwoff) = VR; if (FOX && tid < 64) { unsigned d0_; const unsigned t3_ = at_split3(-FR, d0_); LAS u32x4* ak_ = (LAS u32x4*)(ldsl + AT_FK + (buf) * 2048 + tid * 32); ak_[0] = (u32x4){d0_, t3_ | 0x3f800000u, 0x3f803f80u, 0u}; ak_[1] = (u32x4){0u, 0u, 0u, 0u}; if (tid == 63) *(LAS float*)(ldsl + AT_FL + (buf) * 4) = -FR; } } while (0)
    AT_LOAD(t_end - 1, kA, vA, fA); AT_LOAD(t_end - 2, kB, vB, fB);
    AT_WRITE(0, kA, vA, fA);
    __syncthreads();
    const LAS float* biasrow = (const LAS float*)(ldsl + AT_BIAS) + head * 128;
#define AT_STEP(KL, VL, FL, KW, VW, FW) do { \
        const int cur = (t_end - 1 - t) & 1; \
        AT_LOAD(t - 2, KL, VL, FL); \
        const LAS unsigned char* Kt = ldsl + AT_K + cur * 8192; const LAS unsigned char* Vt = ldsl + AT_V + cur * 8192; const LAS unsigned char* Fk = ldsl + AT_FK + cur * 2048; \
        if (FOX) { \
            if (!wdone && t < wl) {     \
                const float fl_ = *(const LAS float*)(ldsl + AT_FL + cur * 4); \
                if (sbound + fl_ + wave_max_u(-m) < -AT_SKIP) { wdone = true; if (lane == 0) *(LAS unsigned*)(ldsl + AT_DONE + wave * 4) = serial; } \
            } \
            if (!wdone) { \
                if (t <= wl) attn_step<0>(o, m, l, qf, Kt, Vt, Fk, mfr, biasrow, qg, t * 64, lane, t == wl);     \
            } \
        } else attn_step<2>(o, m, l, qf, Kt, Vt, Fk, mfr, biasrow, qg, t * 64, lane); \
        if (t > t_begin) AT_WRITE(cur ^ 1, KW, VW, FW); \
        __syncthreads(); \
        if (FOX) { const bool d_ = lane < 8 ? (*(const LAS unsigned*)(ldsl + AT_DONE + lane * 4) == serial) : true; bdone = __all(d_); }     \
    } while (0)
    bool wdone = false, bdone = false;
    for (int t = t_end - 1;;) {
        AT_STEP(kA, vA, fA, kB, vB, fB); if (bdone || --t < t_begin) break;
        AT_STEP(kB, vB, fB, kA, vA, fA); if (bdone || --t < t_begin) break;
    }
#undef AT_STEP
#undef AT_LOAD
#undef AT_WRITE
    { const auto rr = __builtin_amdgcn_permlane32_swap(__float_as_uint(l), __float_as_uint(l), false, false); l = __uint_as_float(rr[0]) + __uint_as_float(rr[1]); }
    const float inv = 1.f / l;
    bf16_t* op = MIX + (rowbase + qg) * D + (FOX ? 512 : 0) + head * 64 + 4 * hh;
#pragma unroll
    for (int d0 = 0; d0 < 2; ++d0)
#pragma unroll
        for (int j = 0; j < 4; ++j) {
            u32x2 w; w.x = cvt_pk_bf16(o[d0][4 * j] * inv, o[d0][4 * j + 1] * inv); w.y = cvt_pk_bf16(o[d0][4 * j + 2] * inv, o[d0][4 * j + 3] * inv);
            *(u32x2*)(op + 32 * d0 + 8 * j) = w;
        }
}

constexpr int AT_SWA_V = 0, AT_SWA_K = 32768, AT_SWA_BIAS = 65536;
__device__ __forceinline__ void attn_swa_unit(LAS unsigned char* ldsl, int b, int kvh, int qb, const bf16_t* __restrict__ Q, const bf16_t* __restrict__ K, const bf16_t* __restrict__ V,
                                              const float* __restrict__ sinks, bf16_t* __restrict__ MIX, int wave, int lane) {
    const int tid = threadIdx.x, tl = lane & 31, hh = lane >> 5;
    const size_t rowbase = (size_t)b * SEQ;
    const int q0 = qb * 128, tbase = 2 * qb - 2;
    const int head = kvh * 4 + (wave >> 1);
    const int skv = tid >> 3, sc = tid & 7;
    const int kwoff = skv * 128 + ((sc ^ ((skv >> 1) & 7)) * 16), vwoff = (sc >> 2) * 4096 + skv * 64 + (sc & 3) * 16;
    u32x4 kr[4], vr[4];
#pragma unroll
    for (int sl = 0; sl < 4; ++sl) { const int tt = tbase + sl < 0 ? 0 : tbase + sl; const size_t off = (rowbase + (size_t)tt * 64 + skv) * 128 + kvh * 64 + sc * 8; kr[sl] = *(const u32x4*)(K + off); vr[sl] = *(const u32x4*)(V + off); }
#pragma unroll
    for (int sl = 0; sl < 4; ++sl) { *(LAS u32x4*)(ldsl + AT_SWA_K + sl * 8192 + kwoff) = kr[sl]; *(LAS u32x4*)(ldsl + AT_SWA_V + sl * 8192 + vwoff) = vr[sl]; }
    __syncthreads();
    const LAS float* biasrow = (const LAS float*)(ldsl + AT_SWA_BIAS) + head * 256;
    const float sink2 = sinks[head] * LOG2E;
#pragma unroll 1
    for (int ps = 0; ps < 2; ++ps) {
        const int qg = q0 + 64 * ps + 32 * (wave & 1) + tl;
        bf16x8s qf[4];
        { const bf16_t* qp = Q + (rowbase + qg) * 512 + head * 64 + 8 * hh;
#pragma unroll
          for (int ks = 0; ks < 4; ++ks) qf[ks] = *(const bf16x8s*)(qp + 16 * ks); }
        float m = sink2, l = hh == 0 ? 1.f : 0.f;
        bf16x8s mfr = at_mfrag(m, hh);
        f32x16 o[2];
#pragma unroll
        for (int d0 = 0; d0 < 2; ++d0)
#pragma unroll
            for (int r = 0; r < 16; ++r) o[d0][r] = 0.f;
#pragma unroll 1
        for (int j = 2; j >= 0; --j) {
            const int sl = ps + j, t = tbase + sl;
            if (t >= 0) attn_step<2>(o, m, l, qf, ldsl + AT_SWA_K + sl * 8192, ldsl + AT_SWA_V + sl * 8192, ldsl, mfr, biasrow, qg, t * 64, lane);
        }
        { const auto rr = __builtin_amdgcn_permlane32_swap(__float_as_uint(l), __float_as_uint(l), false, false); l = __uint_as_float(rr[0]) + __uint_as_float(rr[1]); }
        const float inv = 1.f / l;
        bf16_t* op = MIX + (rowbase + qg) * D + head * 64 + 4 * hh;
#pragma unroll
        for (int d0 = 0; d0 < 2; ++d0)
#pragma unroll
            for (int jj = 0; jj < 4; ++jj) {
                u32x2 w; w.x = cvt_pk_bf16(o[d0][4 * jj] * inv, o[d0][4 * jj + 1] * inv); w.y = cvt_pk_bf16(o[d0][4 * jj + 2] * inv, o[d0][4 * jj + 3] * inv);
                *(u32x2*)(op + 32 * d0 + 8 * jj) = w;
            }
    }
    __syncthreads();
}

__device__ __forceinline__ void attn_phase(LAS unsigned char* ldsl, const bf16_t* QA, const bf16_t* KA, const bf16_t* VA, const bf16_t* QB, const bf16_t* KB, const bf16_t* VB,
                                           const float* __restrict__ F2, const float* __restrict__ sinks, const float* __restrict__ relb, const float* __restrict__ gqb, const float* __restrict__ gkb,
                                           bf16_t* MIX, unsigned* qctr  , int G, int wave, int lane) {
    for (int i = threadIdx.x; i < 8 * 256; i += 512) { const int h = i >> 8, dist = 191 - (i & 255); ((LAS float*)(ldsl + AT_SWA_BIAS))[i] = (unsigned)dist < 128u ? relb[(int)T5B[dist & 127] * 8 + h] * LOG2E : -INFINITY; }
    if (threadIdx.x < 8) *(LAS unsigned*)(ldsl + AT_DONE + threadIdx.x * 4) = 0u;
    const float sbound = 64.f * C2 * 1.02f * wave_max_u(fabsf(gqb[lane])) * wave_max_u(fabsf(gkb[lane]));
    __syncthreads();
    unsigned serial = 0;
    for (;;) {
        if (threadIdx.x == 0) *(LAS unsigned*)(ldsl + AT_QW) = __hip_atomic_fetch_add(qctr, 1u, __ATOMIC_RELAXED, __HIP_MEMORY_SCOPE_AGENT);
        __syncthreads();
        const unsigned u = *(const LAS unsigned*)(ldsl + AT_QW);
        __syncthreads();
        if (u >= 768u) break;
        if (u < 512u) { const int bh = (int)(u & 31u), qb = 15 - (int)(u >> 5); ++serial;
            attn_unit<true>(ldsl, bh >> 3, bh & 7, qb, QB, KB, VB, 512, F2, sinks, MIX, wave, lane, serial, sbound); }
        else { const int us = (int)u - 512; attn_swa_unit(ldsl, us >> 6, (us >> 5) & 1, us & 31, QA, KA, VA, sinks, MIX, wave, lane); }
    }
}
#define RLX_AGENT __ATOMIC_RELAXED, __HIP_MEMORY_SCOPE_AGENT
#define XB_TMO      128
#define XB_XCNT(j)  (256  + 64 * (j))
#define XB_XSUB(j)  (1280 + 64 * (j))
#define XB_XGEN(j)  (2304 + 64 * (j))
#define XB_TOP      3328
#define XB_TOPGEN   3392
#define XCD_BAR_WORDS 3456
#define XB_SPIN_CAP (1u << 22)

__device__ __forceinline__ unsigned xb_ld(unsigned* p)              { return __hip_atomic_load(p, __ATOMIC_RELAXED, __HIP_MEMORY_SCOPE_AGENT); }
__device__ __forceinline__ unsigned xb_add(unsigned* p, unsigned v) { return __hip_atomic_fetch_add(p, v, __ATOMIC_RELAXED, __HIP_MEMORY_SCOPE_AGENT); }
__device__ __forceinline__ unsigned xb_xcc_id() { return (unsigned)__builtin_amdgcn_s_getreg((3 << 11) | 20) & 0xFu; }
#define XB_SPIN(cond, bar) do { unsigned _sp = 0; while (cond) { __builtin_amdgcn_s_sleep(1); \
    if ((++_sp & 255u) == 0u) { if (xb_ld(&(bar)[XB_TMO])) break; if (_sp > XB_SPIN_CAP) { atomicAdd(&(bar)[XB_TMO], 1u); break; } } } } while (0)

struct XcdBarrier {
    unsigned* bar; unsigned x;
    volatile LAS unsigned* st;
};

__device__ __forceinline__ XcdBarrier xcd_barrier_post(unsigned* bar, volatile LAS unsigned* st) {
    XcdBarrier b; b.bar = bar; b.x = xb_xcc_id(); b.st = st;
    if (threadIdx.x == 0) (void)xb_add(&bar[XB_XCNT(b.x)], 1u);
    return b;
}
__device__ __forceinline__ void xcd_barrier_complete(unsigned* bar, unsigned x, unsigned& nloc, unsigned& nx) {
    const unsigned G = gridDim.x * gridDim.y * gridDim.z;
    unsigned sum, cnt, mine, sp = 0u;
    for (;;) {
        sum = 0u; cnt = 0u; mine = 0u;
#pragma unroll
        for (unsigned j = 0; j < 16; ++j) { const unsigned c = xb_ld(&bar[XB_XCNT(j)]); sum += c; cnt += (c > 0u) ? 1u : 0u; mine = (j == x) ? c : mine; }
        if (sum == G) break;
        __builtin_amdgcn_s_sleep(1);
        if ((++sp & 255u) == 0u) { if (xb_ld(&bar[XB_TMO])) break; if (sp > XB_SPIN_CAP) { atomicAdd(&bar[XB_TMO], 1u); break; } }
    }
    nloc = mine > 0u ? mine : 1u; nx = cnt > 0u ? cnt : 1u;
}

__device__ __forceinline__ void xcd_barrier(const XcdBarrier& b) {
    asm volatile("s_waitcnt vmcnt(0)" ::: "memory");
    __syncthreads();
    if (threadIdx.x == 0) {
        unsigned* bar = b.bar;
        __builtin_amdgcn_s_waitcnt(0);
        unsigned nloc = b.st[0], nx = b.st[1];
        if (nloc == 0u) { xcd_barrier_complete(bar, b.x, nloc, nx); b.st[0] = nloc; b.st[1] = nx; }
        const unsigned old = xb_add(&bar[XB_XSUB(b.x)], 1u);
        const unsigned gen = old / nloc;
        if (old + 1u == (gen + 1u) * nloc) {
            __builtin_amdgcn_fence(__ATOMIC_RELEASE, "agent");
            asm volatile("s_waitcnt vmcnt(0)" ::: "memory");
            const unsigned og = xb_add(&bar[XB_TOP], 1u);
            const unsigned tg = og / nx;
            if (og + 1u == (tg + 1u) * nx) xb_add(&bar[XB_TOPGEN], 1u);
            else XB_SPIN(xb_ld(&bar[XB_TOPGEN]) == tg, bar);
            __builtin_amdgcn_fence(__ATOMIC_ACQUIRE, "agent");
            xb_add(&bar[XB_XGEN(b.x)], 1u);
            asm volatile("s_waitcnt vmcnt(0)" ::: "memory");
        } else {
            XB_SPIN(xb_ld(&bar[XB_XGEN(b.x)]) == gen, bar);
            __builtin_amdgcn_fence(__ATOMIC_ACQUIRE, "agent");
            asm volatile("s_waitcnt vmcnt(0)" ::: "memory");
        }
    }
    __syncthreads();
}
constexpr int LDS_BYTES = 147456;
struct Params { const float* in[17]; float* out; unsigned char* ws; };

__global__ void __launch_bounds__(512, 2) mega(Params p) {
    extern __shared__ __attribute__((aligned(16))) unsigned char lds[];
    const float* x = p.in[0]; const float* relb = p.in[1]; const float* norm_mix = p.in[2]; const float* w_in = p.in[3];
    const float* gqa = p.in[4]; const float* gka = p.in[5]; const float* gqb = p.in[6]; const float* gkb = p.in[7];
    const float* bforget = p.in[8]; const float* sinks = p.in[9]; const float* w_out = p.in[10]; const float* norm_ffn = p.in[11];
    const float* w_query = p.in[12]; const float* sk1 = p.in[13]; const float* sk2 = p.in[14]; const float* eu = p.in[15]; const float* ev = p.in[16];
    float* out = p.out; unsigned char* ws = p.ws;
    bf16_t* WTIN = (bf16_t*)(ws + WS_WTIN); bf16_t* WTOUT = (bf16_t*)(ws + WS_WTOUT); bf16_t* WTQ = (bf16_t*)(ws + WS_WTQ);
    float* LOGF = (float*)(ws + WS_LOGF); float* F2 = (float*)(ws + WS_F2); float* SSQ = (float*)(ws + WS_SSQ);
    int* EIDX = (int*)(ws + WS_EIDX); float* GATE = (float*)(ws + WS_GATE);
    bf16_t* XN = (bf16_t*)(ws + WS_XN); bf16_t* AP = XN;
    bf16_t* QA = (bf16_t*)(ws + WS_QA); bf16_t* KA = (bf16_t*)(ws + WS_KA); bf16_t* VA = (bf16_t*)(ws + WS_VA);
    bf16_t* QB = (bf16_t*)(ws + WS_QB); bf16_t* KB = (bf16_t*)(ws + WS_KB); bf16_t* VB = (bf16_t*)(ws + WS_VB);
    bf16_t* MIX = (bf16_t*)(ws + WS_MIX); bf16_t* QV = (bf16_t*)(ws + WS_QV);

    unsigned char* EU8 = ws + WS_EU8; unsigned char* EV8 = ws + WS_EV8; float* SU = (float*)(ws + WS_SU); float* SV = (float*)(ws + WS_SV); float* RR = (float*)(ws + WS_RR);
    const int tid = threadIdx.x, lane = tid & 63, wave = __builtin_amdgcn_readfirstlane(tid >> 6);
    const int G = gridDim.x, gw = blockIdx.x * 8 + wave, NGW = G * 8;
    LAS unsigned char* ldsl = (LAS unsigned char*)lds;
    if (tid < 4) ((LAS unsigned*)(ldsl + LDS_BYTES - 16))[tid] = 0u;
    __syncthreads();
    const XcdBarrier xbar = xcd_barrier_post((unsigned*)(ws + WS_CTL), (volatile LAS unsigned*)(ldsl + LDS_BYTES - 16));

    {
        LAS float* scr = (LAS float*)(ldsl + wave * 16384);
        constexpr int I_IN = 16 * (NQKV / 32), I_OUT = 16 * (D / 32), I_Q = 16 * 32 * 4;
        for (int it = gw; it < I_IN + I_OUT + I_Q; it += NGW) {
            int r = it;
            if (r < I_Q) { p0_keyfold_item(w_query, sk1, sk2, norm_ffn, WTQ, r, lane); continue; } r -= I_Q;
            if (r < I_IN) { p0_transpose_item<true, true>(w_in, INW, D, NQKV / 32, WTIN, scr, r, lane, norm_mix); continue; } r -= I_IN;
            p0_transpose_item<false>(w_out, D, D, D / 32, WTOUT, scr, r, lane);
        }
        p0_rows(x, norm_mix, w_in, bforget, XN, RR, LOGF, gw, NGW, lane);
    }
    xcd_barrier(xbar);
    {
        { const int cb = G >= 128 ? (int)blockIdx.x - (G - 32) : (int)blockIdx.x;
          if (cb >= 0 && cb < 32) p1_cumsum(cb, (LAS float*)ldsl, LOGF, F2); }
        pg8::Gemm g{XN, WTIN, M, NQKV, D}; pg8::StaticOrder S; S.init(M, NQKV, G, (int)blockIdx.x);
        EpiQKV E{QA, KA, VA, QB, KB, VB, gqa, gka, gqb, gkb, RR};
        pg8::gemm_phase<EpiQKV, pg8::StaticOrder, true, true>(ldsl, g, S, E);
        { const int nfull = (M / 256) * (NQKV / 256) - 2 * G;
          if (nfull > 0 && nfull < G) { if ((int)blockIdx.x >= nfull) { const int qw = ((int)blockIdx.x - nfull) * 8 + wave, NQW = (G - nfull) * 8; p0_quant4_rows<1>(eu, EU8, SU, qw, NQW, lane); p0_quant4_rows<2>(ev, EV8, SV, qw, NQW, lane); } }
          else { p0_quant4_rows<1>(eu, EU8, SU, gw, NGW, lane); p0_quant4_rows<2>(ev, EV8, SV, gw, NGW, lane); } }
    }
    xcd_barrier(xbar);
    attn_phase(ldsl, QA, KA, VA, QB, KB, VB, F2, sinks, relb, gqb, gkb, MIX, (unsigned*)(ws + WS_CTL) + 3584, G, wave, lane);
    xcd_barrier(xbar);
    {
        pg8::Gemm g{MIX, WTOUT, M, D, D}; pg8::StaticOrder S; S.init(M, D, G, (int)blockIdx.x);
        EpiOut E{AP, SSQ};
        pg8::gemm_phase<EpiOut, pg8::StaticOrder, true, true>(ldsl, g, S, E);
    }
    xcd_barrier(xbar);
    {
        pg8::Gemm g{AP, WTQ, M, NQ, D}; pg8::StaticOrder S; S.init(M, NQ, G, (int)blockIdx.x);
        EpiQV E{QV, SSQ};
        pg8::gemm_phase<EpiQV, pg8::StaticOrder, true, true>(ldsl, g, S, E);
    }
    xcd_barrier(xbar);
    {
        LAS unsigned* lut = (LAS unsigned*)(ldsl + TK_LUT_OFF + wave * 8192);
        for (int task = gw; task < (M / 32) * 4; task += NGW) topk_task(task >> 2, task & 3, QV, lut, EIDX, GATE, lane);
    }
    const bool p6local = NGW == (M / 32) * 4 && NGW * 8 == M;
    if (p6local) { __builtin_amdgcn_fence(__ATOMIC_RELEASE, "workgroup"); __syncthreads(); __builtin_amdgcn_fence(__ATOMIC_ACQUIRE, "workgroup"); }
    else xcd_barrier(xbar);
    { auto gbar = [&]() { xcd_barrier(xbar); };
      const int tfirst = p6local ? 64 * (int)blockIdx.x + 8 * wave : gw, tstep = 8 * NGW, tstride = p6local ? 1 : NGW, ntb = p6local ? 1 : (M + 8 * NGW - 1) / (8 * NGW);
      gather_chunked(AP, SSQ, norm_ffn, EIDX, GATE, EU8, EV8, SU, SV, out, ldsl + wave * GQ_WAVE, tfirst, tstep, tstride, ntb, lane, gbar); }
}
}

extern "C" void kernel_launch(void* const* d_in, const int* in_sizes, int n_in, void* d_out, int out_size, void* d_ws, size_t ws_size, hipStream_t stream) {
    static int grid_blocks = 0;
    if (!grid_blocks) {
        int dev = 0, cus = 0, per_cu = 0;
        (void)hipGetDevice(&dev);
        (void)hipDeviceGetAttribute(&cus, hipDeviceAttributeMultiprocessorCount, dev);
        (void)hipFuncSetAttribute((const void*)mk::mega, hipFuncAttributeMaxDynamicSharedMemorySize, mk::LDS_BYTES);
        (void)hipOccupancyMaxActiveBlocksPerMultiprocessor(&per_cu, (const void*)mk::mega, 512, (size_t)mk::LDS_BYTES);
        if (per_cu < 1) fprintf(stderr, "occupancy query says %d blocks/CU\n", per_cu);
        grid_blocks = cus;
    }
    (void)hipMemsetAsync(d_ws, 0, 16384, stream);
    mk::Params p{};
    for (int i = 0; i < 17; ++i) p.in[i] = (const float*)d_in[i];
    p.out = (float*)d_out; p.ws = (unsigned char*)d_ws;
    void* args[] = {&p};
    hipError_t e = hipLaunchCooperativeKernel((void*)mk::mega, dim3(grid_blocks), dim3(512), args, (size_t)mk::LDS_BYTES, stream);
    if (e != hipSuccess) fprintf(stderr, "cooperative launch failed: %s (grid %d)\n", hipGetErrorString(e), grid_blocks);
}
```

Measured before the change: 515.0 us.

## Use int8 MFMA for PEER value gather, widen epilogue stores, tune attention skip

```diff
diff --git a/kernel.hip b/kernel.hip
--- a/kernel.hip
+++ b/kernel.hip
@@ -218,36 +218,38 @@
     }
 };
 struct EpiOut {
-    static constexpr bool PERM = false, AFTER_DRAIN = false;
+    static constexpr bool PERM = true, AFTER_DRAIN = false;
     bf16_t* ap; float* ssq;
     __device__ __forceinline__ void operator()(const f32x4 (&acc)[2][2][4][2], const Unit& u, int wr, int wc, int fr, int fq) const {
-        const int col0 = u.pn * 256 + wc * 32 + 4 * fq;
+        const int col0 = u.pn * 256 + wc * 32 + 8 * fq;
         const int row0 = u.pm * 256 + wr * 64 + fr;
+        u32x4 xc[2][4][2];
+#pragma unroll
+        for (int m = 0; m < 4; ++m)
+#pragma unroll
+            for (int bj = 0; bj < 2; ++bj) xc[0][m][bj] = *(const u32x4*)(ap + (size_t)(row0 + m * 16) * D + col0 + bj * 128);
+        __builtin_amdgcn_sched_barrier(0);
 #pragma unroll
         for (int ai = 0; ai < 2; ++ai) {
-            u32x2 xc[4][2][2];
-#pragma unroll
-            for (int m = 0; m < 4; ++m)
-#pragma unroll
-                for (int bj = 0; bj < 2; ++bj)
-#pragma unroll
-                    for (int n = 0; n < 2; ++n) xc[m][bj][n] = *(const u32x2*)(ap + (size_t)(row0 + ai * 128 + m * 16) * D + col0 + bj * 128 + n * 16);
-            __builtin_amdgcn_sched_barrier(0);
 #pragma unroll
             for (int m = 0; m < 4; ++m) {
                 const int row = row0 + ai * 128 + m * 16; const size_t off = (size_t)row * D + col0; float ss = 0.f;
 #pragma unroll
-                for (int bj = 0; bj < 2; ++bj)
-#pragma unroll
-                    for (int n = 0; n < 2; ++n) {
-                        const size_t o2 = off + bj * 128 + n * 16;
-                        const u32x2 xw = xc[m][bj][n]; const f32x4 v = acc[ai][bj][m][n] + (f32x4){bf_lo(xw.x), bf_hi(xw.x), bf_lo(xw.y), bf_hi(xw.y)};
-                        ss += (v[0] * v[0] + v[1] * v[1]) + (v[2] * v[2] + v[3] * v[3]);
-                        u32x2 w; w.x = cvt_pk_bf16(v[0], v[1]); w.y = cvt_pk_bf16(v[2], v[3]);
-                        *(u32x2*)(ap + o2) = w;
-                    }
+                for (int bj = 0; bj < 2; ++bj) {
+                    const u32x4 xw = xc[ai][m][bj];
+                    const f32x4 v0 = acc[ai][bj][m][0] + (f32x4){bf_lo(xw.x), bf_hi(xw.x), bf_lo(xw.y), bf_hi(xw.y)};
+                    const f32x4 v1 = acc[ai][bj][m][1] + (f32x4){bf_lo(xw.z), bf_hi(xw.z), bf_lo(xw.w), bf_hi(xw.w)};
+                    ss += ((v0[0] * v0[0] + v0[1] * v0[1]) + (v0[2] * v0[2] + v0[3] * v0[3])) + ((v1[0] * v1[0] + v1[1] * v1[1]) + (v1[2] * v1[2] + v1[3] * v1[3]));
+                    u32x4 w; w.x = cvt_pk_bf16(v0[0], v0[1]); w.y = cvt_pk_bf16(v0[2], v0[3]); w.z = cvt_pk_bf16(v1[0], v1[1]); w.w = cvt_pk_bf16(v1[2], v1[3]);
+                    *(u32x4*)(ap + off + bj * 128) = w;
+                }
+                if (ai == 0) {
+#pragma unroll
+                    for (int bj = 0; bj < 2; ++bj) xc[1][m][bj] = *(const u32x4*)(ap + (size_t)(row0 + 128 + m * 16) * D + col0 + bj * 128);
+                }
                 ss += __shfl_xor(ss, 16); ss += __shfl_xor(ss, 32);
                 if (fq == 0) ssq[(size_t)row * 16 + u.pn * 4 + wc] = ss;
+                __builtin_amdgcn_sched_barrier(0);
             }
         }
     }
@@ -329,12 +331,15 @@
         ((u32x4*)dst)[i] = w;
     }
 }
-__device__ __forceinline__ void p0_rows(const float* __restrict__ x, const float* __restrict__ g, const float* __restrict__ w_in, const float* __restrict__ bforget, bf16_t* __restrict__ XN, float* __restrict__ RR, float* __restrict__ logf, int gw, int NGW, int lane) {
+__device__ __forceinline__ void p0_rows(const float* __restrict__ x, const float* __restrict__ g, const float* __restrict__ w_in, const float* __restrict__ bforget, bf16_t* __restrict__ XN, float* __restrict__ RR, float* __restrict__ logf, int gw, int NGW, int lane, LAS unsigned char* wsl  ) {
+    for (int k = threadIdx.x; k < D; k += 512) { const f32x4* wp = (const f32x4*)(w_in + (size_t)k * INW + NQKV); const f32x4 a = wp[0], b = wp[1];
+        LAS f32x4* dp = (LAS f32x4*)(wsl + ((((k >> 8) * 4 + (k & 3)) * 64 + ((k >> 2) & 63)) * 32)); dp[0] = a; dp[1] = b; }
+    __syncthreads();
     f32x4 wa[16], wb[16];
 #pragma unroll
     for (int jj = 0; jj < 4; ++jj)
 #pragma unroll
-        for (int e = 0; e < 4; ++e) { const f32x4* wp = (const f32x4*)(w_in + (size_t)(256 * jj + 4 * lane + e) * INW + NQKV); wa[jj * 4 + e] = wp[0]; wb[jj * 4 + e] = wp[1]; }
+        for (int e = 0; e < 4; ++e) { const LAS f32x4* wp = (const LAS f32x4*)(wsl + (((jj * 4 + e) * 64 + lane) * 32)); wa[jj * 4 + e] = wp[0]; wb[jj * 4 + e] = wp[1]; }
     const float bl = bforget[lane & 7];
 #pragma unroll 1
     for (int rowb = gw; rowb < M; rowb += 4 * NGW) {
@@ -444,6 +449,11 @@
                                                const unsigned char* __restrict__ EU4, const unsigned char* __restrict__ EV4, const float* __restrict__ SU, const float* __restrict__ SV,
                                                float* __restrict__ out, LAS unsigned char* wl, int tfirst, int tstep, int tstride, int ntb  , int lane, const Bar& bar) {
     const int g8 = lane >> 3, pc = lane & 7, g84 = 4 * g8;
+    const int asub = ((lane >> 2) & 1) + 2 * (lane >> 4);
+    const bool arow_ = (lane & 15) < 8;
+    const unsigned am0 = (arow_ && (lane & 3) == 0) ? 0xffffffffu : 0u, am1 = (arow_ && (lane & 3) == 1) ? 0xffffffffu : 0u, am2 = (arow_ && (lane & 3) == 2) ? 0xffffffffu : 0u, am3 = (arow_ && (lane & 3) == 3) ? 0xffffffffu : 0u;
+    const bool vsrc = lane < 8 || (lane >= 24 && lane < 32);
+    const int vrow = lane < 8 ? lane : lane - 16;
     const unsigned pc16 = (unsigned)pc * 16u;
     LAS int* DOT = (LAS int*)(wl + GQ_DOT); LAS float* TOKC = (LAS float*)(wl + GQ_TOKC); LAS unsigned* PKL = (LAS unsigned*)(wl + GQ_PKL);
     LAS unsigned char* H2Q = wl + GQ_H2Q; LAS int* UIMG = (LAS int*)(wl + GQ_UIMG); LAS int* VIMG = (LAS int*)(wl + GQ_VIMG);
@@ -487,9 +497,10 @@
             DOT[i * 128 + lane] = 0; DOT[i * 128 + 64 + lane] = 0;
         }
         u32x4 r[16];
+        int en0 = 0, en1 = 0;
         {
             const int nit = 4 * ntok;
-            int e0 = 0, e1 = 0, en0 = 0, en1 = 0;
+            int e0 = 0, e1 = 0;
             if (ntok > 0) { e0 = eidx[(size_t)t0 * 128 + lane]; e1 = eidx[(size_t)t0 * 128 + 64 + lane]; }
             if (nit > 1) { const int tn = t0 + (1 % ntok) * tstride; en0 = eidx[(size_t)tn * 128 + lane]; en1 = eidx[(size_t)tn * 128 + 64 + lane]; }
             if (nit > 0) {
@@ -506,6 +517,7 @@
                 { const LAS i32x4* hp = (const LAS i32x4*)(H2Q + i * 1024 + 256 * c + 32 * pc); const i32x4 a = hp[0], b = hp[1];
                   hq[0] = a[0]; hq[1] = a[1]; hq[2] = a[2]; hq[3] = a[3]; hq[4] = b[0]; hq[5] = b[1]; hq[6] = b[2]; hq[7] = b[3]; }
                 const unsigned noff = (unsigned)c1 * 128u + pc16;
+                const unsigned char* nbase = more ? EU4 : EV4;
                 unsigned enx = (unsigned)__builtin_amdgcn_ds_bpermute(g84, en0);
 #pragma unroll
                 for (int s_ = 0; s_ < 16; ++s_) {
@@ -516,7 +528,7 @@
 #pragma unroll
                     for (int q = 1; q < 4; ++q) { const int w = (int)r[s_][q]; ah = __builtin_amdgcn_sdot8(w, hq[2 * q], ah, false); al = __builtin_amdgcn_sdot8(w, hq[2 * q + 1], al, false); }
                     UIMG[s_ * GQ_UROW + lane] = 16 * ah + al;
-                    r[s_] = *(const u32x4*)(EU4 + (ecur * 512u + noff));
+                    r[s_] = *(const u32x4*)(nbase + (ecur * 512u + noff));
                     __builtin_amdgcn_sched_barrier(0);
                 }
                 { const LAS int* rp = UIMG + (lane >> 3) * GQ_UROW + 8 * (lane & 7);
@@ -549,13 +561,6 @@
         }
         {
             const int nit = 4 * ntok;
-            int e0 = 0, e1 = 0, en0 = 0, en1 = 0;
-            if (ntok > 0) { e0 = eidx[(size_t)t0 * 128 + lane]; e1 = eidx[(size_t)t0 * 128 + 64 + lane]; }
-            if (nit > 1) { const int tn = t0 + (1 % ntok) * tstride; en0 = eidx[(size_t)tn * 128 + lane]; en1 = eidx[(size_t)tn * 128 + 64 + lane]; }
-            if (nit > 0) {
-#pragma unroll
-                for (int s_ = 0; s_ < 16; ++s_) { const unsigned e = (unsigned)__builtin_amdgcn_ds_bpermute(g84 + 32 * (s_ & 7), s_ < 8 ? e0 : e1); r[s_] = *(const u32x4*)(EV4 + (e * 512u + pc16)); }
-            }
 #pragma unroll 1
             for (int n = 0; n < nit; ++n) {
                 const int c = n / ntok, i = n - c * ntok;
@@ -565,10 +570,11 @@
                 { const int n2 = n + 2; const int i2 = n2 % ntok; const int tn = t0 + i2 * tstride; ef0 = eidx[(size_t)tn * 128 + lane]; ef1 = eidx[(size_t)tn * 128 + 64 + lane]; }
                 const u32x2 xrw = *(const u32x2*)(ap + (size_t)t * D + 256 * c + 4 * lane); const f32x4 xres = {bf_lo(xrw.x), bf_hi(xrw.x), bf_lo(xrw.y), bf_hi(xrw.y)};
                 const unsigned noff = (unsigned)c1 * 128u + pc16;
-                int accl[16], accf[16];
+                i32x4 accl[4], accf[4];
 #pragma unroll
                 for (int G = 0; G < 4; ++G) {
-                    const int cp = (int)PKL[i * 32 + 8 * G + g8];
+                    const int cpA = (int)PKL[i * 32 + 8 * G + asub];
+                    const i32x4 Aop = {(int)((unsigned)cpA & am0), (int)((unsigned)cpA & am1), (int)((unsigned)cpA & am2), (int)((unsigned)cpA & am3)};
                     unsigned en[4];
 #pragma unroll
                     for (int m = 0; m < 4; ++m) { const int s_ = 4 * G + m; en[m] = (unsigned)__builtin_amdgcn_ds_bpermute(g84 + 32 * (s_ & 7), s_ < 8 ? en0 : en1); }
@@ -577,31 +583,29 @@
                         const unsigned x0 = r[4 * G][q], x1_ = r[4 * G + 1][q], x2 = r[4 * G + 2][q], x3 = r[4 * G + 3][q];
                         const unsigned t0_ = __builtin_amdgcn_perm(x1_, x0, 0x05010400u), t1_ = __builtin_amdgcn_perm(x1_, x0, 0x07030602u);
                         const unsigned t2_ = __builtin_amdgcn_perm(x3, x2, 0x05010400u), t3_ = __builtin_amdgcn_perm(x3, x2, 0x07030602u);
-                        unsigned y[4];
-                        y[0] = __builtin_amdgcn_perm(t2_, t0_, 0x05040100u); y[1] = __builtin_amdgcn_perm(t2_, t0_, 0x07060302u);
-                        y[2] = __builtin_amdgcn_perm(t3_, t1_, 0x05040100u); y[3] = __builtin_amdgcn_perm(t3_, t1_, 0x07060302u);
-#pragma unroll
-                        for (int cI = 0; cI < 4; ++cI) {
-                            const int yl = (int)(y[cI] & 0x0f0f0f0fu), yf = (int)y[cI];
-                            if (G == 0) { asm("v_dot4_i32_i8 %0, %1, %2, 0" : "=v"(accl[4 * q + cI]) : "v"(yl), "v"(cp)); asm("v_dot4_i32_i8 %0, %1, %2, 0" : "=v"(accf[4 * q + cI]) : "v"(yf), "v"(cp)); }
-                            else { accl[4 * q + cI] = __builtin_amdgcn_sdot4(yl, cp, accl[4 * q + cI], false); accf[4 * q + cI] = __builtin_amdgcn_sdot4(yf, cp, accf[4 * q + cI], false); }
-                        }
+                        const unsigned y0 = __builtin_amdgcn_perm(t2_, t0_, 0x05040100u), y1 = __builtin_amdgcn_perm(t2_, t0_, 0x07060302u);
+                        const unsigned y2 = __builtin_amdgcn_perm(t3_, t1_, 0x05040100u), y3 = __builtin_amdgcn_perm(t3_, t1_, 0x07060302u);
+                        const i32x4 Bf = {(int)y0, (int)y1, (int)y2, (int)y3};
+                        const i32x4 Bl = {(int)(y0 & 0x0f0f0f0fu), (int)(y1 & 0x0f0f0f0fu), (int)(y2 & 0x0f0f0f0fu), (int)(y3 & 0x0f0f0f0fu)};
+                        const i32x4 z4 = {0, 0, 0, 0};
+                        accf[q] = __builtin_amdgcn_mfma_i32_16x16x64_i8(Aop, Bf, G == 0 ? z4 : accf[q], 0, 0, 0);
+                        accl[q] = __builtin_amdgcn_mfma_i32_16x16x64_i8(Aop, Bl, G == 0 ? z4 : accl[q], 0, 0, 0);
                     }
 #pragma unroll
                     for (int m = 0; m < 4; ++m) r[4 * G + m] = *(const u32x4*)(EV4 + (en[m] * 512u + noff));
                     __builtin_amdgcn_sched_barrier(0);
                 }
-#pragma unroll
-                for (int q = 0; q < 4; ++q) {
-                    *(LAS i32x4*)(VIMG + lane * GQ_VROW + 8 * q) = (i32x4){accl[4 * q], accl[4 * q + 1], accl[4 * q + 2], accl[4 * q + 3]};
-                    *(LAS i32x4*)(VIMG + lane * GQ_VROW + 8 * q + 4) = (i32x4){accf[4 * q] - accl[4 * q], accf[4 * q + 1] - accl[4 * q + 1], accf[4 * q + 2] - accl[4 * q + 2], accf[4 * q + 3] - accl[4 * q + 3]};
+                if (vsrc) {
+#pragma unroll
+                    for (int q = 0; q < 4; ++q) {
+                        *(LAS i32x4*)(VIMG + vrow * GQ_VROW + 8 * q) = accl[q];
+                        *(LAS i32x4*)(VIMG + vrow * GQ_VROW + 8 * q + 4) = accf[q] - accl[q];
+                    }
                 }
-                i32x4 sm = {0, 0, 0, 0};
-#pragma unroll
-                for (int gl = 0; gl < 8; ++gl) sm += *(const LAS i32x4*)(VIMG + (8 * gl + (lane >> 3)) * GQ_VROW + 4 * (lane & 7));
+                const i32x4 sm = *(const LAS i32x4*)(VIMG + (lane >> 3) * GQ_VROW + 4 * (lane & 7)) + *(const LAS i32x4*)(VIMG + (8 + (lane >> 3)) * GQ_VROW + 4 * (lane & 7));
                 const float csc0 = TOKC[i * 8 + 2], csc = (lane & 1) ? csc0 * 0.0625f : csc0, off = ((lane & 1) ? 0.5f : -7.5f) * csc0 * TOKC[i * 8 + 3];
                 f32x4 o; o[0] = xres[0] + (float)sm[0] * csc + off; o[1] = xres[1] + (float)sm[1] * csc + off; o[2] = xres[2] + (float)sm[2] * csc + off; o[3] = xres[3] + (float)sm[3] * csc + off;
-                *(f32x4*)(out + (size_t)t * D + 256 * c + 4 * lane) = o;
+                __builtin_nontemporal_store(o, (f32x4*)(out + (size_t)t * D + 256 * c + 4 * lane));
                 en0 = ef0; en1 = ef1;
             }
         }
@@ -647,6 +651,15 @@
 #pragma unroll
     for (int i = 0; i < 16; ++i) k[i] = __builtin_fmaxf(k[i], k[47 - i]);
     BMERGE16(k, 0);
+}
+__device__ __forceinline__ void top16_of_64_s0(float (&k)[64]) {
+    SORT16(k, 16); SORT16(k, 32);
+#pragma unroll
+    for (int i = 0; i < 16; ++i) k[i] = __builtin_fmaxf(k[i], k[31 - i]);
+    k[46] = __builtin_fmaxf(k[46], k[49]); k[47] = __builtin_fmaxf(k[47], k[48]);
+    BMERGE16(k, 0); BMERGE16(k, 32);
+#pragma unroll
+    for (int i = 0; i < 16; ++i) k[i] = __builtin_fmaxf(k[i], k[47 - i]);
 }
 __device__ __forceinline__ float ctag(float s, unsigned code) { return __uint_as_float((__float_as_uint(s) & 0xffffff00u) | code); }
 __device__ __forceinline__ void topk_load(u32x4 (&w)[8], const bf16_t* __restrict__ srow  ) {
@@ -749,9 +762,7 @@
     cand[47] = ctag(f1[13] + f2[0], 47u);
     cand[48] = ctag(f1[14] + f2[0], 31u);
     cand[49] = ctag(f1[15] + f2[0], 15u);
-#pragma unroll
-    for (int c = 50; c < 64; ++c) cand[c] = -INFINITY;
-    top16_of_64(cand);
+    top16_of_64_s0(cand);
     float sc[16]; unsigned ex[16];
 #pragma unroll
     for (int w = 0; w < 16; ++w) {
@@ -759,7 +770,10 @@
         sc[w] = __uint_as_float(b & 0xffffff00u);
         ex[w] = lut[(code >> 4) * 64 + lane] + lut[(16 + (code & 15u)) * 64 + lane];
     }
-    float sum = 0.f; const float mx = sc[0];
+    float mx = sc[0];
+#pragma unroll
+    for (int w = 1; w < 16; ++w) mx = __builtin_fmaxf(mx, sc[w]);
+    float sum = 0.f;
 #pragma unroll
     for (int w = 0; w < 16; ++w) { sc[w] = __expf(sc[w] - mx); sum += sc[w]; }
     const size_t o = ((size_t)t * 8 + h) * 16;
@@ -813,12 +827,15 @@
                 vf[kvt][s][d0] = (bf16x8s){lo[0], lo[1], lo[2], lo[3], hi[0], hi[1], hi[2], hi[3]};
             }
     __builtin_amdgcn_sched_barrier(0);
-#pragma unroll
-    for (int kvt = 0; kvt < 2; ++kvt) {
+    {
         const f32x16 z = {0.f, 0.f, 0.f, 0.f, 0.f, 0.f, 0.f, 0.f, 0.f, 0.f, 0.f, 0.f, 0.f, 0.f, 0.f, 0.f};
-        p[kvt] = __builtin_amdgcn_mfma_f32_32x32x16_bf16(af[kvt], mfr, z, 0, 0, 0);
-#pragma unroll
-        for (int ks = 0; ks < 4; ++ks) p[kvt] = __builtin_amdgcn_mfma_f32_32x32x16_bf16(kf[kvt][ks], qf[ks], p[kvt], 0, 0, 0);
+        p[0] = __builtin_amdgcn_mfma_f32_32x32x16_bf16(af[0], mfr, z, 0, 0, 0);
+        p[1] = __builtin_amdgcn_mfma_f32_32x32x16_bf16(af[1], mfr, z, 0, 0, 0);
+#pragma unroll
+        for (int ks = 0; ks < 4; ++ks) {
+            p[0] = __builtin_amdgcn_mfma_f32_32x32x16_bf16(kf[0][ks], qf[ks], p[0], 0, 0, 0);
+            p[1] = __builtin_amdgcn_mfma_f32_32x32x16_bf16(kf[1][ks], qf[ks], p[1], 0, 0, 0);
+        }
     }
     if (MODE == 1 || (MODE == 0 && diag)) {
 #pragma unroll
@@ -872,6 +889,19 @@
         }
 }
 
+__device__ __forceinline__ void at_store_out(const f32x16 (&o)[2], float inv, bf16_t* op) {
+#pragma unroll
+    for (int d0 = 0; d0 < 2; ++d0)
+#pragma unroll
+        for (int i = 0; i < 2; ++i) {
+            const int ja = 8 * i, jb = 8 * i + 4;
+            const unsigned ax = cvt_pk_bf16(o[d0][ja] * inv, o[d0][ja + 1] * inv), ay = cvt_pk_bf16(o[d0][ja + 2] * inv, o[d0][ja + 3] * inv);
+            const unsigned bx = cvt_pk_bf16(o[d0][jb] * inv, o[d0][jb + 1] * inv), by = cvt_pk_bf16(o[d0][jb + 2] * inv, o[d0][jb + 3] * inv);
+            const auto rx = __builtin_amdgcn_permlane32_swap(ax, bx, false, false); const auto ry = __builtin_amdgcn_permlane32_swap(ay, by, false, false);
+            u32x4 w; w.x = rx[0]; w.y = ry[0]; w.z = rx[1]; w.w = ry[1];
+            *(u32x4*)(op + 32 * d0 + 16 * i) = w;
+        }
+}
 template <bool FOX>
 __device__ __forceinline__ void attn_unit(LAS unsigned char* ldsl, int b, int hk, int qblk, const bf16_t* __restrict__ Q, const bf16_t* __restrict__ K, const bf16_t* __restrict__ V, int kvpitch,
                                           const float* __restrict__ F2, const float* __restrict__ sinks, bf16_t* __restrict__ MIX, int wave, int lane, unsigned serial, float sbound) {
@@ -912,7 +942,8 @@
         if (FOX) { \
             if (!wdone && t < wl) {     \
                 const float fl_ = *(const LAS float*)(ldsl + AT_FL + cur * 4); \
-                if (sbound + fl_ + wave_max_u(-m) < -AT_SKIP) { wdone = true; if (lane == 0) *(LAS unsigned*)(ldsl + AT_DONE + wave * 4) = serial; } \
+                if (__any(m != mseen)) { mseen = m; mneg = wave_max_u(-m); }     \
+                if (sbound + fl_ + mneg < -AT_SKIP) { wdone = true; if (lane == 0) *(LAS unsigned*)(ldsl + AT_DONE + wave * 4) = (serial << 8) | (unsigned)t; } \
             } \
             if (!wdone) { \
                 if (t <= wl) attn_step<0>(o, m, l, qf, Kt, Vt, Fk, mfr, biasrow, qg, t * 64, lane, t == wl);     \
@@ -920,9 +951,9 @@
         } else attn_step<2>(o, m, l, qf, Kt, Vt, Fk, mfr, biasrow, qg, t * 64, lane); \
         if (t > t_begin) AT_WRITE(cur ^ 1, KW, VW, FW); \
         __syncthreads(); \
-        if (FOX) { const bool d_ = lane < 8 ? (*(const LAS unsigned*)(ldsl + AT_DONE + lane * 4) == serial) : true; bdone = __all(d_); }     \
+        if (FOX) { const unsigned mk_ = lane < 8 ? *(const LAS unsigned*)(ldsl + AT_DONE + lane * 4) : ((serial << 8) | 255u); bdone = __all((mk_ >> 8) == serial && (mk_ & 255u) >= (unsigned)t); }     \
     } while (0)
-    bool wdone = false, bdone = false;
+    bool wdone = false, bdone = false; float mseen = m, mneg = wave_max_u(-m);
     for (int t = t_end - 1;;) {
         AT_STEP(kA, vA, fA, kB, vB, fB); if (bdone || --t < t_begin) break;
         AT_STEP(kB, vB, fB, kA, vA, fA); if (bdone || --t < t_begin) break;
@@ -932,14 +963,7 @@
 #undef AT_WRITE
     { const auto rr = __builtin_amdgcn_permlane32_swap(__float_as_uint(l), __float_as_uint(l), false, false); l = __uint_as_float(rr[0]) + __uint_as_float(rr[1]); }
     const float inv = 1.f / l;
-    bf16_t* op = MIX + (rowbase + qg) * D + (FOX ? 512 : 0) + head * 64 + 4 * hh;
-#pragma unroll
-    for (int d0 = 0; d0 < 2; ++d0)
-#pragma unroll
-        for (int j = 0; j < 4; ++j) {
-            u32x2 w; w.x = cvt_pk_bf16(o[d0][4 * j] * inv, o[d0][4 * j + 1] * inv); w.y = cvt_pk_bf16(o[d0][4 * j + 2] * inv, o[d0][4 * j + 3] * inv);
-            *(u32x2*)(op + 32 * d0 + 8 * j) = w;
-        }
+    at_store_out(o, inv, MIX + (rowbase + qg) * D + (FOX ? 512 : 0) + head * 64 + 8 * hh);
 }
 
 constexpr int AT_SWA_V = 0, AT_SWA_K = 32768, AT_SWA_BIAS = 65536;
@@ -980,14 +1004,7 @@
         }
         { const auto rr = __builtin_amdgcn_permlane32_swap(__float_as_uint(l), __float_as_uint(l), false, false); l = __uint_as_float(rr[0]) + __uint_as_float(rr[1]); }
         const float inv = 1.f / l;
-        bf16_t* op = MIX + (rowbase + qg) * D + head * 64 + 4 * hh;
-#pragma unroll
-        for (int d0 = 0; d0 < 2; ++d0)
-#pragma unroll
-            for (int jj = 0; jj < 4; ++jj) {
-                u32x2 w; w.x = cvt_pk_bf16(o[d0][4 * jj] * inv, o[d0][4 * jj + 1] * inv); w.y = cvt_pk_bf16(o[d0][4 * jj + 2] * inv, o[d0][4 * jj + 3] * inv);
-                *(u32x2*)(op + 32 * d0 + 8 * jj) = w;
-            }
+        at_store_out(o, inv, MIX + (rowbase + qg) * D + head * 64 + 8 * hh);
     }
     __syncthreads();
 }
@@ -1114,7 +1131,8 @@
             if (r < I_IN) { p0_transpose_item<true, true>(w_in, INW, D, NQKV / 32, WTIN, scr, r, lane, norm_mix); continue; } r -= I_IN;
             p0_transpose_item<false>(w_out, D, D, D / 32, WTOUT, scr, r, lane);
         }
-        p0_rows(x, norm_mix, w_in, bforget, XN, RR, LOGF, gw, NGW, lane);
+        __syncthreads();
+        p0_rows(x, norm_mix, w_in, bforget, XN, RR, LOGF, gw, NGW, lane, ldsl);
     }
     xcd_barrier(xbar);
     {
```

Result: faster. 487.0 us (-5.4%).
